# Performance work log

Measured on AMD Instinct MI355X. Metric: run time of the kernel, lower is better.

Reference implementation:

```python
"""Two-layer interleaved hybrid decoder trunk (causal).

Layer i uses token mixer (i mod 2): 0 -> multi-scale retention (chunkwise recurrent form),
1 -> forgetting attention (softmax attention with cumulative log-forget-gate bias).
Every layer: macaron half-step SwiGLU, token mixer, macaron half-step SwiGLU, then a
Gemma-3n style gated per-layer input embedding. Pre-RMSNorm everywhere, one final RMSNorm.

Inputs:
  x            (BATCH, SEQ, D_MODEL)
  p            (DEPTH, BATCH, SEQ, D_PLE)
  norm_w       (DEPTH, 4, D_MODEL)           gains: ffn1, mixer, ffn2, per-layer-input gate
  ffn_w_in     (DEPTH, 2, D_MODEL, 2*D_FF)   [gate | up] for the two half FFNs
  ffn_w_out    (DEPTH, 2, D_FF, D_MODEL)
  ret_w_in     (N_RET, D_MODEL, RET_IN)      [q | k | v | g]
  ret_gn_w     (N_RET, RET_HEADS, RET_DV)
  ret_w_out    (N_RET, RET_HEADS*RET_DV, D_MODEL)
  fox_w_in     (N_FOX, D_MODEL, FOX_IN)      [q | k | v | forget logits]
  fox_b_f      (N_FOX, FOX_HEADS)
  fox_w_out    (N_FOX, D_MODEL, D_MODEL)
  ple_w_proj   (DEPTH, D_PLE, D_MODEL)
  ple_w_gate   (DEPTH, D_MODEL, D_MODEL)
  final_norm_w (D_MODEL,)
Output: (BATCH, SEQ, D_MODEL)
"""
import jax, jax.numpy as jnp
from jax import lax

D_MODEL = 1024
BATCH = 8
SEQ = 4096
DEPTH = 2

N_MIXERS = 2
N_RET = (DEPTH + 1) // 2
N_FOX = DEPTH // 2
D_PLE = 256
D_FF = 2816
EPS = 1e-6
RET_DK = 256
RET_HEADS = D_MODEL // RET_DK
RET_DV = 2 * RET_DK
RET_CHUNK = 128
ROPE_BASE = 10000.0
RET_IN = RET_HEADS * (2 * RET_DK + 2 * RET_DV)
FOX_DH = 64
FOX_HEADS = D_MODEL // FOX_DH
FOX_BLOCK = 128
FOX_IN = 3 * FOX_HEADS * FOX_DH + FOX_HEADS


def rmsnorm(x, w):
    xf = x.astype(jnp.float32)
    y = xf * lax.rsqrt(jnp.mean(xf * xf, axis=-1, keepdims=True) + EPS)
    return (y * w.astype(jnp.float32)).astype(x.dtype)


def swiglu(x, w_in, w_out):
    g, u = jnp.split(x @ w_in, 2, axis=-1)
    return (jax.nn.silu(g) * u) @ w_out


def rotary(x, pos):
    half = x.shape[-1] // 2
    inv_freq = ROPE_BASE ** (-jnp.arange(half, dtype=jnp.float32) / half)
    ang = pos[:, None] * inv_freq[None, :]
    cos = jnp.cos(ang)[None, :, None, :]
    sin = jnp.sin(ang)[None, :, None, :]
    xf = x.astype(jnp.float32)
    x1, x2 = xf[..., :half], xf[..., half:]
    return jnp.concatenate([x1 * cos - x2 * sin, x1 * sin + x2 * cos], axis=-1).astype(x.dtype)


def retention(h, w_in, gn_w, w_out):
    B, S, _ = h.shape
    H, DK, DV, C = RET_HEADS, RET_DK, RET_DV, RET_CHUNK
    NC = S // C
    q, k, v, g = jnp.split(h @ w_in, [H * DK, 2 * H * DK, 2 * H * DK + H * DV], axis=-1)
    pos = jnp.arange(S, dtype=jnp.float32)
    q = rotary(q.reshape(B, S, H, DK), pos)
    k = rotary(k.reshape(B, S, H, DK), pos) * (DK ** -0.5)
    v = v.reshape(B, S, H, DV)
    log_gamma = jnp.log1p(-jnp.exp2(-5.0 - jnp.arange(H, dtype=jnp.float32)))
    idx = jnp.arange(C, dtype=jnp.float32)
    diff = idx[:, None] - idx[None, :]
    decay_intra = jnp.where(diff[None] >= 0,
                            jnp.exp(log_gamma[:, None, None] * jnp.maximum(diff, 0.0)[None]), 0.0)
    zeta = jnp.exp(log_gamma[:, None] * (C - 1 - idx)[None, :])
    xi = jnp.exp(log_gamma[:, None] * (idx + 1)[None, :]).T
    gamma_c = jnp.exp(log_gamma * C)

    def to_chunks(t):
        return t.reshape(B, NC, C, H, t.shape[-1]).transpose(1, 0, 2, 3, 4)

    def step(state, inp):
        qc, kc, vc = inp
        qf, kf, vf = (t.astype(jnp.float32) for t in (qc, kc, vc))
        s = jnp.einsum('bqhd,bkhd->bhqk', qf, kf) * decay_intra[None]
        inner = jnp.einsum('bhqk,bkhe->bqhe', s, vf)
        cross = jnp.einsum('bqhd,bhde->bqhe', qf, state) * xi[None, :, :, None]
        new_state = gamma_c[None, :, None, None] * state + jnp.einsum('bkhd,hk,bkhe->bhde', kf, zeta, vf)
        return new_state, (inner + cross).astype(qc.dtype)

    state0 = jnp.zeros((B, H, DK, DV), jnp.float32)
    _, o = lax.scan(step, state0, (to_chunks(q), to_chunks(k), to_chunks(v)))
    o = o.transpose(1, 0, 2, 3, 4).reshape(B, S, H, DV)
    o = rmsnorm(o, gn_w)
    y = jax.nn.silu(g) * o.reshape(B, S, H * DV)
    return y @ w_out


def forgetting_attention(h, w_in, b_f, w_out):
    B, S, D = h.shape
    H, DH, Q = FOX_HEADS, FOX_DH, FOX_BLOCK
    NB = S // Q
    q, k, v, fz = jnp.split(h @ w_in, [H * DH, 2 * H * DH, 3 * H * DH], axis=-1)
    q = q.reshape(B, S, H, DH).transpose(0, 2, 1, 3)
    k = k.reshape(B, S, H, DH).transpose(0, 2, 1, 3)
    v = v.reshape(B, S, H, DH).transpose(0, 2, 1, 3)
    log_f = jax.nn.log_sigmoid(fz.astype(jnp.float32) + b_f.astype(jnp.float32))
    c = jnp.cumsum(log_f, axis=1).transpose(0, 2, 1)
    kpos = jnp.arange(S)
    scale = DH ** -0.5

    def block(i):
        start = i * Q
        qb = lax.dynamic_slice_in_dim(q, start, Q, axis=2)
        cb = lax.dynamic_slice_in_dim(c, start, Q, axis=2)
        logits = (jnp.einsum('bhqd,bhkd->bhqk', qb, k).astype(jnp.float32) * scale
                  + cb[..., None] - c[:, :, None, :])
        qpos = start + jnp.arange(Q)
        logits = jnp.where((kpos[None, :] <= qpos[:, None])[None, None], logits, -jnp.inf)
        w = jax.nn.softmax(logits, axis=-1)
        return jnp.einsum('bhqk,bhkd->bhqd', w.astype(v.dtype), v)

    o = lax.map(block, jnp.arange(NB))
    o = o.transpose(1, 0, 3, 2, 4).reshape(B, S, H * DH)
    return o @ w_out


def setup_inputs(seed: int = 0) -> dict:
    key = jax.random.key(seed)
    ks = jax.random.split(key, 14)
    f32 = jnp.float32
    nrm = lambda k, shape, fan: jax.random.normal(k, shape, f32) * (fan ** -0.5)
    return {
        "x": jax.random.normal(ks[0], (BATCH, SEQ, D_MODEL), f32),
        "p": jax.random.normal(ks[1], (DEPTH, BATCH, SEQ, D_PLE), f32),
        "norm_w": 1.0 + 0.02 * jax.random.normal(ks[2], (DEPTH, 4, D_MODEL), f32),
        "ffn_w_in": nrm(ks[3], (DEPTH, 2, D_MODEL, 2 * D_FF), D_MODEL),
        "ffn_w_out": nrm(ks[4], (DEPTH, 2, D_FF, D_MODEL), D_FF),
        "ret_w_in": nrm(ks[5], (N_RET, D_MODEL, RET_IN), D_MODEL),
        "ret_gn_w": 1.0 + 0.02 * jax.random.normal(ks[6], (N_RET, RET_HEADS, RET_DV), f32),
        "ret_w_out": nrm(ks[7], (N_RET, RET_HEADS * RET_DV, D_MODEL), RET_HEADS * RET_DV),
        "fox_w_in": nrm(ks[8], (N_FOX, D_MODEL, FOX_IN), D_MODEL),
        "fox_b_f": jax.random.uniform(ks[9], (N_FOX, FOX_HEADS), f32, 1.0, 4.0),
        "fox_w_out": nrm(ks[10], (N_FOX, D_MODEL, D_MODEL), D_MODEL),
        "ple_w_proj": nrm(ks[11], (DEPTH, D_PLE, D_MODEL), D_PLE),
        "ple_w_gate": nrm(ks[12], (DEPTH, D_MODEL, D_MODEL), D_MODEL),
        "final_norm_w": 1.0 + 0.02 * jax.random.normal(ks[13], (D_MODEL,), f32),
    }


def reference(x, p, norm_w, ffn_w_in, ffn_w_out, ret_w_in, ret_gn_w, ret_w_out,
              fox_w_in, fox_b_f, fox_w_out, ple_w_proj, ple_w_gate, final_norm_w):
    h = x
    for i in range(DEPTH):
        nw = norm_w[i]
        h = h + 0.5 * swiglu(rmsnorm(h, nw[0]), ffn_w_in[i, 0], ffn_w_out[i, 0])
        hn = rmsnorm(h, nw[1])
        j = i // N_MIXERS
        if i % N_MIXERS == 0:
            h = h + retention(hn, ret_w_in[j], ret_gn_w[j], ret_w_out[j])
        else:
            h = h + forgetting_attention(hn, fox_w_in[j], fox_b_f[j], fox_w_out[j])
        h = h + 0.5 * swiglu(rmsnorm(h, nw[2]), ffn_w_in[i, 1], ffn_w_out[i, 1])
        gate = jax.nn.sigmoid(rmsnorm(h, nw[3]) @ ple_w_gate[i])
        h = h + gate * (p[i] @ ple_w_proj[i])
    return rmsnorm(h, final_norm_w)
```

## Files before the change

kernel.hip:

```cpp
#include <hip/hip_runtime.h>
#include <hip/hip_cooperative_groups.h>
#include <cstdio>
#include <cstdint>
namespace cg = cooperative_groups;
#define GAS __attribute__((address_space(1)))
#define LAS __attribute__((address_space(3)))
namespace pg8 {
#define PG8_LAS __attribute__((address_space(3)))
typedef unsigned short bf16_t;
typedef short bf16x8 __attribute__((ext_vector_type(8)));
typedef float f32x4 __attribute__((ext_vector_type(4)));
typedef unsigned u32x4 __attribute__((ext_vector_type(4)));
constexpr int BM = 256, BK = 64, HALF = 128, HTB = HALF * BK * 2  , STAGE_BYTES = 8 * HTB, NXCD = 8, WGM = 8;

__host__ __device__ __forceinline__ int lds_byte(int r, int c) { const int st = (r >> 4) * 2 + (c >> 5), rr = r & 15, cc = c & 31, ob = rr * 64 + cc * 2; return st * 1024 + (ob ^ (((ob >> 9) & 1) << 5)); }
__host__ __device__ __forceinline__ void stage_rc(int b, int& R, int& C) { const int st = b / 1024, sb = b % 1024, swz = sb ^ (((sb >> 9) & 1) << 5); R = (st >> 1) * 16 + swz / 64; C = (st & 1) * 32 + (swz % 64) / 2; }
__host__ __device__ __forceinline__ int perm32(int rho) { const int n = rho >> 4, i = rho & 15; return 8 * (i >> 2) + 4 * n + (i & 3); }

struct Unit { int pm, pn; };
struct Gemm { const bf16_t* A; const bf16_t* Bt; int M, N, K; };

struct StaticOrder {
    int nM, nN, nwg, G, c;
    __host__ __device__ void init(int M, int N, int G_, int c_) { nM = M / BM; nN = N / BM; nwg = nM * nN; G = G_; c = c_; }
    __host__ __device__ bool next(int i, Unit& u) const {
        const long L = (long)i * G + c; if (L >= nwg) return false;
        int wgid = (int)L; { const int q = nwg / NXCD, r = nwg % NXCD, xcd = wgid % NXCD, off = wgid / NXCD; wgid = (xcd < r ? xcd * (q + 1) : r * (q + 1) + (xcd - r) * q) + off; }
        const int nig = WGM * nN, gid = wgid / nig, fm = gid * WGM, gsz = (nM - fm) < WGM ? (nM - fm) : WGM;
        u.pm = fm + ((wgid % nig) % gsz); u.pn = (wgid % nig) / gsz; return true;
    }
    __device__ __forceinline__ void a_ready(const Unit&) const {}
    __device__ __forceinline__ void done(const Unit&) const {}
};
typedef float f32x2_t __attribute__((ext_vector_type(2))); typedef __bf16 bf16x2_t __attribute__((ext_vector_type(2)));
__device__ __forceinline__ unsigned cvt_pk_bf16(float lo, float hi) { const f32x2_t v = {lo, hi}; const bf16x2_t b = __builtin_convertvector(v, bf16x2_t); return __builtin_bit_cast(unsigned, b); }
__device__ __forceinline__ u32x4 pack8(const f32x4 v0, const f32x4 v1) { u32x4 w; w.x = cvt_pk_bf16(v0[0], v0[1]); w.y = cvt_pk_bf16(v0[2], v0[3]); w.z = cvt_pk_bf16(v1[0], v1[1]); w.w = cvt_pk_bf16(v1[2], v1[3]); return w; }
__device__ __forceinline__ float bflo(unsigned u) { return __uint_as_float(u << 16); }
__device__ __forceinline__ float bfhi(unsigned u) { return __uint_as_float(u & 0xffff0000u); }
__device__ __forceinline__ void unpack8(const u32x4 w, f32x4& v0, f32x4& v1) { v0 = (f32x4){bflo(w.x), bfhi(w.x), bflo(w.y), bfhi(w.y)}; v1 = (f32x4){bflo(w.z), bfhi(w.z), bflo(w.w), bfhi(w.w)}; }
__device__ __forceinline__ float sigm(float x) { return __builtin_amdgcn_rcpf(1.0f + __builtin_amdgcn_exp2f(-1.4426950408889634f * x)); }
__device__ __forceinline__ f32x4 silu4(const f32x4 x) { return (f32x4){x[0] * sigm(x[0]), x[1] * sigm(x[1]), x[2] * sigm(x[2]), x[3] * sigm(x[3])}; }
__device__ __forceinline__ f32x4 sigm4(const f32x4 x) { return (f32x4){sigm(x[0]), sigm(x[1]), sigm(x[2]), sigm(x[3])}; }
__device__ __forceinline__ float sum16(const float* p) { const f32x4* q = (const f32x4*)p; const f32x4 a = q[0], b = q[1], c = q[2], d = q[3];
    return (((a[0] + a[1]) + (a[2] + a[3])) + ((b[0] + b[1]) + (b[2] + b[3]))) + (((c[0] + c[1]) + (c[2] + c[3])) + ((d[0] + d[1]) + (d[2] + d[3]))); }
__device__ __forceinline__ float rinv_of(const float* ss, int r) { return 1.0f / sqrtf(sum16(ss + (size_t)r * 16) * (1.0f / 1024.0f) + 1e-6f); }
#define EPI_ARGS const f32x4 (&acc)[2][2][4][2], const Unit& u, int wr, int wc, int fr, int fq
#define EPI_ROWS(ai, m) (u.pm * BM + (ai) * HALF + wr * 64 + (m) * 16 + fr)

struct EpiSwiglu { static constexpr bool PERM = true, AFTER_DRAIN = false; bf16_t* act; const float* ss;
    __device__ __forceinline__ void operator()(EPI_ARGS) const {
        const int col0 = u.pn * HALF + wc * 32 + 8 * fq;
#pragma unroll
        for (int ai = 0; ai < 2; ++ai)
#pragma unroll
            for (int m = 0; m < 4; ++m) { const int r = EPI_ROWS(ai, m); const float ri = rinv_of(ss, r);
                const f32x4 a0 = silu4(acc[ai][0][m][0] * ri) * (acc[ai][1][m][0] * ri), a1 = silu4(acc[ai][0][m][1] * ri) * (acc[ai][1][m][1] * ri);
                *(u32x4*)(act + (size_t)r * 2816 + col0) = pack8(a0, a1); }
    }
};
struct EpiRes { static constexpr bool PERM = true, AFTER_DRAIN = false; const bf16_t* rin; bf16_t* rout; float* ssn; float scale;
    __device__ __forceinline__ void operator()(EPI_ARGS) const {
#pragma unroll
        for (int ai = 0; ai < 2; ++ai)
#pragma unroll
            for (int m = 0; m < 4; ++m) { const int r = EPI_ROWS(ai, m); float sq = 0.f;
#pragma unroll
                for (int bj = 0; bj < 2; ++bj) { const size_t off = (size_t)r * 1024 + u.pn * BM + bj * HALF + wc * 32 + 8 * fq;
                    f32x4 h0, h1; unpack8(*(const u32x4*)(rin + off), h0, h1);
                    const f32x4 v0 = h0 + acc[ai][bj][m][0] * scale, v1 = h1 + acc[ai][bj][m][1] * scale;
                    *(u32x4*)(rout + off) = pack8(v0, v1);
                    sq += (v0[0] * v0[0] + v0[1] * v0[1]) + (v0[2] * v0[2] + v0[3] * v0[3]) + (v1[0] * v1[0] + v1[1] * v1[1]) + (v1[2] * v1[2] + v1[3] * v1[3]); }
                sq += __shfl_xor(sq, 16); sq += __shfl_xor(sq, 32); if (fq == 0) ssn[(size_t)r * 16 + u.pn * 4 + wc] = sq; }
    }
};
template <bool F32OUT> struct EpiPle { static constexpr bool PERM = true, AFTER_DRAIN = false; const bf16_t* rin; bf16_t* rout; float* fout; float* ssn; const float* ss; const bf16_t* pp;
    __device__ __forceinline__ void operator()(EPI_ARGS) const {
#pragma unroll
        for (int ai = 0; ai < 2; ++ai)
#pragma unroll
            for (int m = 0; m < 4; ++m) { const int r = EPI_ROWS(ai, m); const float ri = rinv_of(ss, r); float sq = 0.f;
#pragma unroll
                for (int bj = 0; bj < 2; ++bj) { const size_t off = (size_t)r * 1024 + u.pn * BM + bj * HALF + wc * 32 + 8 * fq;
                    f32x4 p0, p1, h0, h1; unpack8(*(const u32x4*)(pp + off), p0, p1); unpack8(*(const u32x4*)(rin + off), h0, h1);
                    const f32x4 v0 = h0 + sigm4(acc[ai][bj][m][0] * ri) * p0, v1 = h1 + sigm4(acc[ai][bj][m][1] * ri) * p1;
                    if (F32OUT) { *(f32x4*)(fout + off) = v0; *(f32x4*)(fout + off + 4) = v1; }
                    else { *(u32x4*)(rout + off) = pack8(v0, v1);
                        sq += (v0[0] * v0[0] + v0[1] * v0[1]) + (v0[2] * v0[2] + v0[3] * v0[3]) + (v1[0] * v1[0] + v1[1] * v1[1]) + (v1[2] * v1[2] + v1[3] * v1[3]); } }
                if (!F32OUT) { sq += __shfl_xor(sq, 16); sq += __shfl_xor(sq, 32); if (fq == 0) ssn[(size_t)r * 16 + u.pn * 4 + wc] = sq; } }
    }
};
struct EpiPlain { static constexpr bool PERM = true, AFTER_DRAIN = false; bf16_t* O; int ldc; const float* ss; int split_cols; size_t split_stride; float scale0;
    __device__ __forceinline__ void operator()(EPI_ARGS) const {
        int colt = u.pn * BM; bf16_t* base = O; float sc = 1.f;
        if (split_cols) { const int t = colt / split_cols; base += (size_t)t * split_stride; colt -= t * split_cols; if (t == 0) sc = scale0; }
        const int col0 = colt + wc * 32 + 8 * fq;
#pragma unroll
        for (int ai = 0; ai < 2; ++ai)
#pragma unroll
            for (int m = 0; m < 4; ++m) { const int r = EPI_ROWS(ai, m); const float ri = (ss ? rinv_of(ss, r) : 1.0f) * sc;
#pragma unroll
                for (int bj = 0; bj < 2; ++bj) *(u32x4*)(base + (size_t)r * ldc + col0 + bj * HALF) = pack8(acc[ai][bj][m][0] * ri, acc[ai][bj][m][1] * ri); }
    }
};
struct EpiRetIn { static constexpr bool PERM = true, AFTER_DRAIN = false; bf16_t* Qt; bf16_t* Kt; bf16_t* V; const float* ss; const float* rope  ;
    __device__ __forceinline__ void operator()(EPI_ARGS) const {
        const int pn = u.pn;
        if (pn >= 8) {
            const int col0 = (pn - 8) * BM + wc * 32 + 8 * fq;
#pragma unroll
            for (int ai = 0; ai < 2; ++ai)
#pragma unroll
                for (int m = 0; m < 4; ++m) { const int r = EPI_ROWS(ai, m); const float ri = rinv_of(ss, r);
#pragma unroll
                    for (int bj = 0; bj < 2; ++bj) *(u32x4*)(V + (size_t)r * 2048 + col0 + bj * HALF) = pack8(acc[ai][bj][m][0] * ri, acc[ai][bj][m][1] * ri); }
            return;
        }
        const bool isk = pn >= 4; const int hd = pn & 3; bf16_t* outp = isk ? Kt : Qt;
        const float lg = log2f(1.0f - exp2f(-5.0f - (float)hd));
        const int j0 = wc * 32 + 8 * fq;
#pragma unroll
        for (int ai = 0; ai < 2; ++ai)
#pragma unroll
            for (int m = 0; m < 4; ++m) { const int r = EPI_ROWS(ai, m); const int pos = r & 4095; const float e1 = (float)((pos & 63) + 1) * lg;
                const float f = rinv_of(ss, r) * (isk ? 0.0625f * exp2f(-e1) : exp2f(e1));
                const f32x4* cs = (const f32x4*)(rope + ((size_t)pos * 128 + j0) * 2);
                const f32x4 c01 = cs[0], c23 = cs[1], c45 = cs[2], c67 = cs[3];
                const f32x4 x10 = acc[ai][0][m][0] * f, x11 = acc[ai][0][m][1] * f, x20 = acc[ai][1][m][0] * f, x21 = acc[ai][1][m][1] * f;
                const f32x4 cc0 = (f32x4){c01[0], c01[2], c23[0], c23[2]}, sn0 = (f32x4){c01[1], c01[3], c23[1], c23[3]};
                const f32x4 cc1 = (f32x4){c45[0], c45[2], c67[0], c67[2]}, sn1 = (f32x4){c45[1], c45[3], c67[1], c67[3]};
                const f32x4 y10 = x10 * cc0 - x20 * sn0, y11 = x11 * cc1 - x21 * sn1, y20 = x10 * sn0 + x20 * cc0, y21 = x11 * sn1 + x21 * cc1;
                bf16_t* rowp = outp + (size_t)r * 1024 + hd * 256 + j0;
                *(u32x4*)(rowp) = pack8(y10, y11); *(u32x4*)(rowp + HALF) = pack8(y20, y21); }
    }
};
struct EpiRetGate { static constexpr bool PERM = true, AFTER_DRAIN = false; bf16_t* Y; const float* ss; const float* hss; const float* gnw;
    __device__ __forceinline__ void operator()(EPI_ARGS) const {
        const int hd = u.pn >> 1;
#pragma unroll
        for (int ai = 0; ai < 2; ++ai)
#pragma unroll
            for (int m = 0; m < 4; ++m) { const int r = EPI_ROWS(ai, m); const float ri = rinv_of(ss, r); const float hr = 1.0f / sqrtf(sum16(hss + ((size_t)r * 4 + hd) * 16) * (1.0f / 512.0f) + 1e-6f);
#pragma unroll
                for (int bj = 0; bj < 2; ++bj) { const int c = u.pn * BM + bj * HALF + wc * 32 + 8 * fq; bf16_t* p = Y + (size_t)r * 2048 + c;
                    f32x4 o0, o1; unpack8(*(const u32x4*)p, o0, o1);
                    const f32x4 g0 = *(const f32x4*)(gnw + c) * hr, g1 = *(const f32x4*)(gnw + c + 4) * hr;
                    *(u32x4*)p = pack8(silu4(acc[ai][bj][m][0] * ri) * o0 * g0, silu4(acc[ai][bj][m][1] * ri) * o1 * g1); }
            }
    }
};
template <class Epi, class Sched, bool ALIGN_EPI = false, bool SP2 = false>
__device__ __forceinline__ void gemm_phase(PG8_LAS unsigned char* lds, const Gemm g, const Sched& S, const Epi& E) {
    int tid_ = threadIdx.x; asm volatile("" : "+v"(tid_));
    const int tid = tid_, wid = __builtin_amdgcn_readfirstlane(tid >> 6), lane = tid & 63, wr = wid >> 2, wc = wid & 3, fr = lane & 15, fq = lane >> 4;
    const int K = g.K, nt = K / BK;
    unsigned voffA[2], voffB[2];
#pragma unroll
    for (int i = 0; i < 2; ++i) { int R, C; stage_rc(tid * 16 + i * 8192, R, C); const int Rb = Epi::PERM ? ((R & ~31) + perm32(R & 31)) : R;
        voffA[i] = (unsigned)(R * K + C) * 2u; voffB[i] = (unsigned)(Rb * K + C) * 2u; }
    const size_t kstep = (size_t)(BK * 2);
    const size_t hstep = (size_t)HALF * K * 2;
    const size_t tstep = 2 * hstep;
    const unsigned ldsw = (unsigned)wid * 1024u;
    const int aoff = lds_byte(wr * 64 + fr, fq * 8), boff = lds_byte(wc * 32 + fr, fq * 8);
#define PG8_SA(b, h) (((b) * 2 + (h)) * HTB)
#define PG8_SB(b, h) ((4 + (b) * 2 + (h)) * HTB)
#define PG8_STAGE(bufoff, gbase, voff) do { _Pragma("unroll") for (int _i = 0; _i < 2; ++_i) \
        __builtin_amdgcn_global_load_lds((const unsigned*)((const char*)(gbase) + (voff)[_i]), (PG8_LAS unsigned*)(lds + (bufoff) + ldsw + _i * 8192), 16, 0, 0); } while (0)
#define PG8_LDA(dst, b, h) do { _Pragma("unroll") for (int m = 0; m < 4; ++m) _Pragma("unroll") for (int k = 0; k < 2; ++k) dst[m][k] = *(const PG8_LAS bf16x8*)(lds + PG8_SA(b, h) + aoff + m * 2048 + k * 1024); } while (0)
#define PG8_LDB(dst, b, h) do { _Pragma("unroll") for (int n = 0; n < 2; ++n) _Pragma("unroll") for (int k = 0; k < 2; ++k) dst[n][k] = *(const PG8_LAS bf16x8*)(lds + PG8_SB(b, h) + boff + n * 2048 + k * 1024); } while (0)
#define PG8_MMA(ai, bj, At, Bt) do { __builtin_amdgcn_s_setprio(1); _Pragma("unroll") for (int m = 0; m < 4; ++m) _Pragma("unroll") for (int n = 0; n < 2; ++n) _Pragma("unroll") for (int k = 0; k < 2; ++k) \
        acc[ai][bj][m][n] = __builtin_amdgcn_mfma_f32_16x16x32_bf16(Bt[n][k], At[m][k], acc[ai][bj][m][n], 0, 0, 0); __builtin_amdgcn_s_setprio(0); } while (0)
#define PG8_WAIT_V(n) asm volatile("s_waitcnt vmcnt(" #n ")" ::: "memory")
#define PG8_WAIT_L(n) asm volatile("s_waitcnt lgkmcnt(" #n ")" ::: "memory")
#define PG8_BAR __builtin_amdgcn_s_barrier()
#define PG8_SCHED __builtin_amdgcn_sched_barrier(0)
    Unit cur, nxt; int ui = 0;
    if (!S.next(0, cur)) return;
    f32x4 acc[2][2][4][2];
#pragma unroll
    for (int a = 0; a < 2; ++a)
#pragma unroll
        for (int b = 0; b < 2; ++b)
#pragma unroll
            for (int m = 0; m < 4; ++m)
#pragma unroll
                for (int n = 0; n < 2; ++n) acc[a][b][m][n] = (f32x4){0.f, 0.f, 0.f, 0.f};
    bf16x8 At[4][2], B0[2][2], B1[2][2];
    const char* cA = (const char*)g.A + (size_t)cur.pm * tstep; const char* cB = (const char*)g.Bt + (size_t)cur.pn * tstep;
    S.a_ready(cur);
    if constexpr (SP2) {
        PG8_STAGE(PG8_SB(0, 0), cB, voffB); PG8_STAGE(PG8_SB(0, 1), cB + hstep, voffB); PG8_STAGE(PG8_SA(0, 0), cA, voffA); PG8_STAGE(PG8_SA(0, 1), cA + hstep, voffA);
        if (wr == 1) PG8_BAR;
        PG8_WAIT_V(2); PG8_BAR;
        PG8_STAGE(PG8_SB(1, 0), cB + kstep, voffB); PG8_STAGE(PG8_SA(1, 0), cA + kstep, voffA); PG8_STAGE(PG8_SB(1, 1), cB + hstep + kstep, voffB);
        PG8_WAIT_V(6); PG8_BAR;
    } else {
        PG8_STAGE(PG8_SB(0, 0), cB, voffB); PG8_STAGE(PG8_SA(0, 0), cA, voffA); PG8_STAGE(PG8_SB(0, 1), cB + hstep, voffB); PG8_STAGE(PG8_SA(0, 1), cA + hstep, voffA);
        if (wr == 1) PG8_BAR;
        PG8_WAIT_V(4); PG8_BAR;
        PG8_STAGE(PG8_SB(1, 0), cB + kstep, voffB); PG8_STAGE(PG8_SA(1, 0), cA + kstep, voffA); PG8_STAGE(PG8_SB(1, 1), cB + hstep + kstep, voffB);
        PG8_WAIT_V(6); PG8_BAR;
    }
    for (;;) {
        const bool has_next = S.next(ui + 1, nxt);
        const char* nA = has_next ? (const char*)g.A + (size_t)nxt.pm * tstep : cA; const char* nB = has_next ? (const char*)g.Bt + (size_t)nxt.pn * tstep : cB;
        for (int t = 0; t < nt; t += 2) {
            const bool last = (t == nt - 2);
            const char* a1 = cA + (size_t)(t + 1) * kstep;
            const char* a2 = last ? nA : cA + (size_t)(t + 2) * kstep; const char* b2 = last ? nB : cB + (size_t)(t + 2) * kstep;
            const char* a3 = a2 + kstep; const char* b3 = b2 + kstep;
            if (last && has_next) S.a_ready(nxt);
            if constexpr (SP2) {
            PG8_LDB(B0, 0, 0); PG8_LDB(B1, 0, 1); PG8_SCHED; PG8_LDA(At, 0, 0); PG8_STAGE(PG8_SA(1, 1), a1 + hstep, voffA);
            PG8_WAIT_V(8); PG8_WAIT_L(0); PG8_BAR; PG8_MMA(0, 0, At, B0); PG8_MMA(0, 1, At, B1); PG8_BAR; PG8_SCHED;
            PG8_LDA(At, 0, 1); PG8_STAGE(PG8_SB(0, 0), b2, voffB); PG8_STAGE(PG8_SB(0, 1), b2 + hstep, voffB); PG8_STAGE(PG8_SA(0, 0), a2, voffA);
            PG8_WAIT_V(8); PG8_WAIT_L(0); PG8_BAR; PG8_MMA(1, 0, At, B0); PG8_MMA(1, 1, At, B1); PG8_BAR; PG8_SCHED;
            PG8_LDB(B0, 1, 0); PG8_LDB(B1, 1, 1); PG8_SCHED; PG8_LDA(At, 1, 0); PG8_STAGE(PG8_SA(0, 1), a2 + hstep, voffA);
            PG8_WAIT_V(8); PG8_WAIT_L(0); PG8_BAR; PG8_MMA(0, 0, At, B0); PG8_MMA(0, 1, At, B1); PG8_BAR; PG8_SCHED;
            PG8_LDA(At, 1, 1); PG8_STAGE(PG8_SB(1, 0), b3, voffB); PG8_STAGE(PG8_SB(1, 1), b3 + hstep, voffB); PG8_STAGE(PG8_SA(1, 0), a3, voffA);
            PG8_WAIT_V(8); PG8_WAIT_L(0); PG8_BAR; PG8_MMA(1, 0, At, B0); PG8_MMA(1, 1, At, B1); PG8_BAR; PG8_SCHED;
            } else {
            PG8_LDB(B0, 0, 0); PG8_SCHED; PG8_LDA(At, 0, 0); PG8_STAGE(PG8_SA(1, 1), a1 + hstep, voffA);
            PG8_WAIT_L(8); PG8_BAR; PG8_WAIT_L(0); PG8_MMA(0, 0, At, B0); PG8_BAR; PG8_SCHED;
            PG8_LDB(B1, 0, 1); PG8_STAGE(PG8_SB(0, 0), b2, voffB);
            PG8_BAR; PG8_WAIT_L(0); PG8_MMA(0, 1, At, B1); PG8_BAR;
            PG8_LDA(At, 0, 1); PG8_STAGE(PG8_SA(0, 0), a2, voffA);
            PG8_BAR; PG8_WAIT_L(0); PG8_MMA(1, 0, At, B0); PG8_BAR; PG8_SCHED;
            PG8_STAGE(PG8_SB(0, 1), b2 + hstep, voffB);
            PG8_WAIT_V(6); PG8_BAR; PG8_MMA(1, 1, At, B1); PG8_BAR;
            PG8_LDB(B0, 1, 0); PG8_SCHED; PG8_LDA(At, 1, 0); PG8_STAGE(PG8_SA(0, 1), a2 + hstep, voffA);
            PG8_WAIT_L(8); PG8_BAR; PG8_WAIT_L(0); PG8_MMA(0, 0, At, B0); PG8_BAR; PG8_SCHED;
            PG8_LDB(B1, 1, 1); PG8_STAGE(PG8_SB(1, 0), b3, voffB);
            PG8_BAR; PG8_WAIT_L(0); PG8_MMA(0, 1, At, B1); PG8_BAR;
            PG8_LDA(At, 1, 1); PG8_STAGE(PG8_SA(1, 0), a3, voffA);
            PG8_BAR; PG8_WAIT_L(0); PG8_MMA(1, 0, At, B0); PG8_BAR; PG8_SCHED;
            PG8_STAGE(PG8_SB(1, 1), b3 + hstep, voffB);
            PG8_WAIT_V(6); PG8_BAR; PG8_MMA(1, 1, At, B1); PG8_BAR;
            }
        }
        if constexpr (ALIGN_EPI) { if (wr == 0) PG8_BAR; }
        if constexpr (!Epi::AFTER_DRAIN) { E(acc, cur, wr, wc, fr, fq); S.done(cur); }
        if (!has_next) break;
#pragma unroll
        for (int a = 0; a < 2; ++a)
#pragma unroll
            for (int b = 0; b < 2; ++b)
#pragma unroll
                for (int m = 0; m < 4; ++m)
#pragma unroll
                    for (int n = 0; n < 2; ++n) acc[a][b][m][n] = (f32x4){0.f, 0.f, 0.f, 0.f};
        cur = nxt; cA = nA; cB = nB; ++ui;
        if constexpr (ALIGN_EPI) { if (wr == 1) PG8_BAR; }
    }
    PG8_WAIT_V(0);
    if constexpr (!ALIGN_EPI) { if (wr == 0) PG8_BAR; }
    PG8_BAR;
    if constexpr (Epi::AFTER_DRAIN) { E.fused(acc, cur, wr, wc, fr, fq, lds, wid, lane); S.done(cur); }
#undef PG8_SA
#undef PG8_SB
#undef PG8_STAGE
#undef PG8_LDA
#undef PG8_LDB
#undef PG8_MMA
#undef PG8_WAIT_V
#undef PG8_WAIT_L
#undef PG8_BAR
#undef PG8_SCHED
}
}
#include <hip/hip_bf16.h>
#include <cmath>
namespace attn_body {
using bf16=__hip_bfloat16;
using bf16x8=__attribute__((ext_vector_type(8)))short;
using s16x4=__attribute__((ext_vector_type(4)))short;
using f32x16=__attribute__((ext_vector_type(16)))float;
using u32x4=__attribute__((ext_vector_type(4)))unsigned;
constexpr int BATCH=8,NHEAD=16,SEQ=4096,D=64,DM=NHEAD*D;
constexpr int NW=8,QBLK=32,QB=QBLK*NW,KVBLK=64,NQB=SEQ/QB;
constexpr int ATTN_PITCH=DM, ATTN_UNIT_ROWS=QB;
__device__ __forceinline__ int crow(int r,int hi){return (r&3)+8*(r>>2)+4*hi;}
#define SBAR() __builtin_amdgcn_sched_barrier(0)
__device__ __forceinline__ void cmask(f32x16&p0,f32x16&p1,int jb,int qrel,int hi){
  const float NEG=-INFINITY; int kb=64*jb+4*hi;
  #pragma unroll
  for(int r=0;r<16;++r){int kv=kb+(r&3)+8*(r>>2); if(kv>qrel)p0[r]=NEG; if(kv+32>qrel)p1[r]=NEG;}
}

constexpr int NSLOT=3, SLOTB=8192;
typedef float f32x4_t __attribute__((ext_vector_type(4)));
constexpr int LDS_K=0, LDS_V=NSLOT*SLOTB, LDS_WS=2*NSLOT*SLOTB, LDS_OST=LDS_WS+NW*64*4, LDS_NB=LDS_OST+NW*4096, LDS_BYTES=LDS_NB+SEQ*4;
constexpr float C2=0.125f*1.4426950408889634f;
__device__ __forceinline__ void glds16(const void*gsrc,unsigned lds_dst){unsigned keep;
  asm volatile("s_mov_b32 %0, m0\n\ts_mov_b32 m0, %2\n\ts_nop 0\n\tglobal_load_lds_dwordx4 %1, off\n\ts_mov_b32 m0, %0":"=&s"(keep):"v"(gsrc),"s"(lds_dst):"memory");}
__device__ __forceinline__ float max3f(float a,float b,float c){float r;asm("v_max3_f32 %0, %1, %2, %3":"=v"(r):"v"(a),"v"(b),"v"(c));return r;}
__device__ __forceinline__ float max2f(float a,float b){float r;asm("v_max_f32_e32 %0, %1, %2":"=v"(r):"v"(a),"v"(b));return r;}
__device__ __forceinline__ float fadd_s(float a,float b){float r;asm("v_add_f32_e32 %0, %1, %2":"=v"(r):"v"(a),"v"(b));return r;}
__device__ __forceinline__ float fsub_s(float a,float b){float r;asm("v_sub_f32_e32 %0, %1, %2":"=v"(r):"v"(a),"v"(b));return r;}
typedef float f32x2_t __attribute__((ext_vector_type(2))); typedef __bf16 bf16x2_t __attribute__((ext_vector_type(2)));
__device__ __forceinline__ unsigned cvtpk_s(float lo,float hi){f32x2_t v={lo,hi};bf16x2_t b=__builtin_convertvector(v,bf16x2_t);return __builtin_bit_cast(unsigned,b);}
#define WAIT_BAR(N) asm volatile("s_waitcnt vmcnt(" #N ") lgkmcnt(0)\n\ts_barrier":::"memory")

__device__ __forceinline__ void qkt(f32x16&p0,f32x16&p1,const char*Kslot,const bf16x8*qr,int r32,int hi){
  const char*kb=Kslot+hi*1024+r32*16;
  #pragma unroll
  for(int d0=0;d0<4;++d0){
    const bf16x8 b0=*reinterpret_cast<const bf16x8*>(kb+d0*2048);
    const bf16x8 b1=*reinterpret_cast<const bf16x8*>(kb+d0*2048+512);
    p0=__builtin_amdgcn_mfma_f32_32x32x16_bf16(b0,qr[d0],p0,0,0,0);p1=__builtin_amdgcn_mfma_f32_32x32x16_bf16(b1,qr[d0],p1,0,0,0);}
}
typedef __attribute__((address_space(3))) const char* lds_cptr;
typedef short v4i16_t __attribute__((ext_vector_type(4)));
__device__ __forceinline__ void kload8(bf16x8*kf,lds_cptr kp){
  kf[0]=*(const __attribute__((address_space(3))) bf16x8*)(kp);      kf[1]=*(const __attribute__((address_space(3))) bf16x8*)(kp+512);
  kf[2]=*(const __attribute__((address_space(3))) bf16x8*)(kp+2048); kf[3]=*(const __attribute__((address_space(3))) bf16x8*)(kp+2560);
  kf[4]=*(const __attribute__((address_space(3))) bf16x8*)(kp+4096); kf[5]=*(const __attribute__((address_space(3))) bf16x8*)(kp+4608);
  kf[6]=*(const __attribute__((address_space(3))) bf16x8*)(kp+6144); kf[7]=*(const __attribute__((address_space(3))) bf16x8*)(kp+6656);
}
__device__ __forceinline__ void kload2(bf16x8*kf,lds_cptr kp,int j){ kf[2*j]=*(const __attribute__((address_space(3))) bf16x8*)(kp+j*2048); kf[2*j+1]=*(const __attribute__((address_space(3))) bf16x8*)(kp+j*2048+512); }
__device__ __forceinline__ s16x4 vtr(lds_cptr p){ return __builtin_bit_cast(s16x4,__builtin_amdgcn_ds_read_tr16_b64_v4i16((__attribute__((address_space(3))) v4i16_t*)p)); }
__device__ __forceinline__ float rowmax(const f32x16&p0,const f32x16&p1){
  float a=max3f(p0[0],p0[1],p1[0]),b=max3f(p0[2],p0[3],p1[1]);a=max3f(a,p1[2],p1[3]);
  #pragma unroll
  for(int r=4;r<16;r+=4){a=max3f(a,p0[r],p0[r+1]);b=max3f(b,p0[r+2],p0[r+3]);a=max3f(a,p1[r],p1[r+1]);b=max3f(b,p1[r+2],p1[r+3]);}
  const float m=max2f(a,b);
  auto rr=__builtin_amdgcn_permlane32_swap(__float_as_uint(m),__float_as_uint(m),false,false);
  return max2f(__uint_as_float(rr[0]),__uint_as_float(rr[1]));
}
__device__ __forceinline__ void pv(f32x16*o,int vb,bf16x8 pa0,bf16x8 pa1,bf16x8 pa2,bf16x8 pa3){
  #pragma unroll
  for(int d0=0;d0<2;++d0){s16x4 lo[4],hi[4];
    #pragma unroll
    for(int ks=0;ks<4;++ks){
      asm volatile("ds_read_b64_tr_b16 %0,%1 offset:%c2":"=&v"(lo[ks]):"v"(vb),"i"(d0*4096+ks*1024):"memory");
      asm volatile("ds_read_b64_tr_b16 %0,%1 offset:%c2":"=&v"(hi[ks]):"v"(vb),"i"(d0*4096+ks*1024+512):"memory");}
    asm volatile("s_waitcnt lgkmcnt(0)":::"memory");SBAR();
    #define PK(k) (bf16x8){lo[k][0],lo[k][1],lo[k][2],lo[k][3],hi[k][0],hi[k][1],hi[k][2],hi[k][3]}
    o[d0]=__builtin_amdgcn_mfma_f32_32x32x16_bf16(pa0,PK(0),o[d0],0,0,0);
    o[d0]=__builtin_amdgcn_mfma_f32_32x32x16_bf16(pa1,PK(1),o[d0],0,0,0);
    o[d0]=__builtin_amdgcn_mfma_f32_32x32x16_bf16(pa2,PK(2),o[d0],0,0,0);
    o[d0]=__builtin_amdgcn_mfma_f32_32x32x16_bf16(pa3,PK(3),o[d0],0,0,0);
    #undef PK
  }
}

#ifndef ATTN_STORE16
#define ATTN_STORE16(p,v) (*(u32x4*)(p)=(v))
#endif
template<int THRL> __device__ __forceinline__ void attn_unit(int b,int h,int qb,const bf16*Q,const bf16*__restrict__ K,const bf16*__restrict__ V,bf16*O,char*shm,bool live){
  const __attribute__((address_space(3))) float* nbp=(const __attribute__((address_space(3))) float*)(lds_cptr)(shm+LDS_NB);
  #define BIASC(C0,C1,t) do{ const __attribute__((address_space(3))) float* bp_=nbp+(t)*64+4*hi; \
    _Pragma("unroll") for(int g_=0;g_<4;++g_){ const f32x4_t a_=*(const __attribute__((address_space(3))) f32x4_t*)(bp_+8*g_); const f32x4_t b_=*(const __attribute__((address_space(3))) f32x4_t*)(bp_+32+8*g_); \
      C0[4*g_]=a_[0]-mhat;C0[4*g_+1]=a_[1]-mhat;C0[4*g_+2]=a_[2]-mhat;C0[4*g_+3]=a_[3]-mhat; C1[4*g_]=b_[0]-mhat;C1[4*g_+1]=b_[1]-mhat;C1[4*g_+2]=b_[2]-mhat;C1[4*g_+3]=b_[3]-mhat; } }while(0)

  int tid_=threadIdx.x; asm volatile("":"+v"(tid_)); const int tid=tid_,lane=tid&63,r32=lane&31,hi=lane>>5; const int wid=__builtin_amdgcn_readfirstlane(tid>>6);
  const long rowbase=(long)b*SEQ; const int q0=qb*QB;
  const bf16*Qw=Q+(rowbase+q0+wid*QBLK)*DM+h*D;
  const bf16*Kh=K+rowbase*DM+h*D,*Vh=V+rowbase*DM+h*D;
  const unsigned lds0=(unsigned)(uintptr_t)shm;
  float*wsf=(float*)(shm+LDS_WS)+wid*64;
  const bf16*ksrc=Kh+(long)lane*DM+wid*8;
  const bf16*vsrc=Vh+(long)(16*(wid&3)+(lane>>2))*DM+(wid>>2)*32+(lane&3)*8;
  const unsigned kdst=lds0+LDS_K+wid*1024, vdst=lds0+LDS_V+wid*1024;
  #define DMA_K(t,slot) glds16(ksrc+(long)(t)*KVBLK*DM,(unsigned)__builtin_amdgcn_readfirstlane(kdst+(slot)))
  #define DMA_V(t,slot) glds16(vsrc+(long)(t)*KVBLK*DM,(unsigned)__builtin_amdgcn_readfirstlane(vdst+(slot)))
  const int vb0=(int)(lds0+LDS_V)+((lane>>4)&1)*32+(lane&3)*8+(4*hi+((lane&15)>>2))*64;
  const char*Kbase=shm+LDS_K; bf16x8 kf[8];
  const lds_cptr shm3=(lds_cptr)shm; const lds_cptr kp0=shm3+LDS_K+hi*1024+r32*16; const lds_cptr vp0=shm3+LDS_V+((lane>>4)&1)*32+(lane&3)*8+(4*hi+((lane&15)>>2))*64;
  const int NT=(q0+QB)/KVBLK;
  DMA_K(0,0);DMA_V(0,0);DMA_K(1,SLOTB);
  bf16x8 qr[4];
  #pragma unroll
  for(int d0=0;d0<4;++d0)qr[d0]=*reinterpret_cast<const bf16x8*>(&Qw[(long)r32*DM+d0*16+hi*8]);
  float mhat=0.f,l_reg=0.f;f32x16 o[2];o[0]=f32x16{};o[1]=f32x16{};
  const int qrel=wid*QBLK+r32;
  #define CMASK(P0,P1,t) do{int jb_=(t)-(NT-4); if(jb_>=0)cmask(P0,P1,jb_,qrel,hi);}while(0)
  bool resc=false;
  #define START(P0,P1) do{ const float rm=rowmax(P0,P1); resc=false; \
    { const float dl=rm; mhat=fadd_s(mhat,dl); \
      _Pragma("unroll") for(int r=0;r<16;++r){P0[r]=fsub_s(P0[r],dl);P1[r]=fsub_s(P1[r],dl);} \
      } \
    _Pragma("unroll") for(int r=0;r<16;++r)P0[r]=__builtin_amdgcn_exp2f(P0[r]); }while(0)
  #define RESC() do{ if(resc){ asm volatile("s_waitcnt lgkmcnt(0)":::"memory"); \
      _Pragma("unroll") for(int d_=0;d_<2;++d_) _Pragma("unroll") for(int r=0;r<16;++r)o[d_][r]*=wsf[crow(r,hi)]; } }while(0)
  f32x16 pA0,pA1,pB0,pB1;
  int sl_prev=0,sl_cur=0,sl_next=SLOTB;
  #define ROT() do{sl_prev=sl_cur;sl_cur=sl_next;sl_next=(sl_next==(NSLOT-1)*SLOTB)?0:sl_next+SLOTB;}while(0)
  DMA_K(2,2*SLOTB);
  WAIT_BAR(3);
  BIASC(pA0,pA1,0); qkt(pA0,pA1,Kbase,qr,r32,hi);asm volatile("s_nop 15\n\ts_nop 7":"+v"(pA0),"+v"(pA1));CMASK(pA0,pA1,0);
  START(pA0,pA1);
  _Pragma("unroll") for(int r=0;r<16;++r)pA1[r]=__builtin_amdgcn_exp2f(pA1[r]);
  BIASC(pB0,pB1,1);
  WAIT_BAR(0);
  DMA_K(3,0);DMA_V(1,SLOTB);
  ROT();
  kload8(kf,kp0+sl_cur);
  WAIT_BAR(2);
  s16x4 vlo[8],vhi[8]; u32x4 pw0,pw1,pw2,pw3;
  #define PKW(P,B) cvtpk_s(P[B],P[B+1])
  #define PAF(k) __builtin_bit_cast(bf16x8,pw##k)
  #define VFR(i) (bf16x8){vlo[i][0],vlo[i][1],vlo[i][2],vlo[i][3],vhi[i][0],vhi[i][1],vhi[i][2],vhi[i][3]}
  #define PIN(x) asm volatile("":"+v"(x))
  #define MX3(a,b,c) __builtin_fmaxf(__builtin_fmaxf((a),(b)),(c))
  #define GAPA(MF,A0,A1,A2,A3,W0,W1,PW) do{ MF; sacc+=A0; sacc+=A1; sacc+=A2; sacc+=A3; PIN(sacc); W0; W1; PIN(PW); SBAR(); }while(0)
  #define EX(v) __builtin_amdgcn_exp2f(v)
  #define GAPB(MF,X,B,Z) do{ MF; X[B]=EX(X[B]); X[B+1]=EX(X[B+1]); X[B+2]=EX(X[B+2]); X[B+3]=EX(X[B+3]); PIN(X); Z[B]-=mhat; Z[B+1]-=mhat; Z[B+2]-=mhat; Z[B+3]-=mhat; PIN(Z); SBAR(); }while(0)
  #define BIASLD(Z0,Z1,t) do{ const __attribute__((address_space(3))) float* bp_=nbp+(t)*64+4*hi; \
    _Pragma("unroll") for(int g_=0;g_<4;++g_){ const f32x4_t a_=*(const __attribute__((address_space(3))) f32x4_t*)(bp_+8*g_); const f32x4_t b_=*(const __attribute__((address_space(3))) f32x4_t*)(bp_+32+8*g_); \
      Z0[4*g_]=a_[0];Z0[4*g_+1]=a_[1];Z0[4*g_+2]=a_[2];Z0[4*g_+3]=a_[3]; Z1[4*g_]=b_[0];Z1[4*g_+1]=b_[1];Z1[4*g_+2]=b_[2];Z1[4*g_+3]=b_[3]; } }while(0)
  #define VRD(i) do{ vlo[i]=vtr(vp_+(((i)>>2)*4096+((i)&3)*1024)); vhi[i]=vtr(vp_+(((i)>>2)*4096+((i)&3)*1024+512)); }while(0)
  #define KRD(G,j) do{ if(G){ kload2(kf,kp0+sl_next,j); SBAR(); } }while(0)
  #define STEP(C0,C1,P0,P1,t,GK,GV,GL) do{ SBAR(); \
    const lds_cptr vp_=vp0+sl_prev; \
    VRD(0); SBAR(); float sacc=(P0[0]+P0[1]); \
    GAPA(C0=__builtin_amdgcn_mfma_f32_32x32x16_bf16(kf[0],qr[0],C0,0,0,0), P0[2],P0[3],P0[4],P0[5],     pw0[0]=PKW(P0,0), pw0[1]=PKW(P0,2), pw0); \
    VRD(4); SBAR(); GAPA(C1=__builtin_amdgcn_mfma_f32_32x32x16_bf16(kf[1],qr[0],C1,0,0,0), P0[6],P0[7],P0[8],P0[9],     pw0[2]=PKW(P0,4), pw0[3]=PKW(P0,6), pw0); \
    VRD(1); SBAR(); GAPA(C0=__builtin_amdgcn_mfma_f32_32x32x16_bf16(kf[2],qr[1],C0,0,0,0),   P0[10],P0[11],P0[12],P0[13], pw1[0]=PKW(P0,8), pw1[1]=PKW(P0,10), pw1); \
    VRD(5); SBAR(); GAPA(C1=__builtin_amdgcn_mfma_f32_32x32x16_bf16(kf[3],qr[1],C1,0,0,0),   P0[14],P0[15],P1[0],P1[1],   pw1[2]=PKW(P0,12),pw1[3]=PKW(P0,14), pw1); \
    VRD(2); SBAR(); GAPA(C0=__builtin_amdgcn_mfma_f32_32x32x16_bf16(kf[4],qr[2],C0,0,0,0),   P1[2],P1[3],P1[4],P1[5],     pw2[0]=PKW(P1,0), pw2[1]=PKW(P1,2), pw2); \
    VRD(6); SBAR(); GAPA(C1=__builtin_amdgcn_mfma_f32_32x32x16_bf16(kf[5],qr[2],C1,0,0,0),   P1[6],P1[7],P1[8],P1[9],     pw2[2]=PKW(P1,4), pw2[3]=PKW(P1,6), pw2); \
    VRD(3); SBAR(); GAPA(C0=__builtin_amdgcn_mfma_f32_32x32x16_bf16(kf[6],qr[3],C0,0,0,0),   P1[10],P1[11],P1[12],P1[13], pw3[0]=PKW(P1,8), pw3[1]=PKW(P1,10), pw3); \
    VRD(7); SBAR(); GAPA(C1=__builtin_amdgcn_mfma_f32_32x32x16_bf16(kf[7],qr[3],C1,0,0,0),   P1[14],P1[15],0.f,0.f,       pw3[2]=PKW(P1,12),pw3[3]=PKW(P1,14), pw3); \
    l_reg+=sacc; \
    if(GK){DMA_K((t)+3,sl_cur);} if(GV){DMA_V((t)+1,sl_next);} \
    CMASK(C0,C1,t); \
    { float a=MX3(C0[0],C0[1],C1[0]),b=MX3(C0[2],C0[3],C1[1]); a=MX3(a,C1[2],C1[3]); \
      _Pragma("unroll") for(int r=4;r<16;r+=4){a=MX3(a,C0[r],C0[r+1]);b=MX3(b,C0[r+2],C0[r+3]);a=MX3(a,C1[r],C1[r+1]);b=MX3(b,C1[r+2],C1[r+3]);} \
      float rm=__builtin_fmaxf(a,b); { auto rr=__builtin_amdgcn_permlane32_swap(__float_as_uint(rm),__float_as_uint(rm),false,false); rm=__builtin_fmaxf(__uint_as_float(rr[0]),__uint_as_float(rr[1])); } \
      resc=false; \
      if(__builtin_expect(__any(rm>(float)THRL),0)){ const float dl=__builtin_fmaxf(rm,0.f); mhat+=dl; \
        _Pragma("unroll") for(int r=0;r<16;++r){C0[r]-=dl;C1[r]-=dl;} \
        const float f=__builtin_amdgcn_exp2f(-dl); l_reg*=f; if(hi==0)wsf[r32]=f; resc=true; } } \
    SBAR(); BIASLD(P0,P1,(t)+1); SBAR(); \
    GAPB(o[0]=__builtin_amdgcn_mfma_f32_32x32x16_bf16(PAF(0),VFR(0),o[0],0,0,0), C0,0,P0); \
    GAPB(o[1]=__builtin_amdgcn_mfma_f32_32x32x16_bf16(PAF(0),VFR(4),o[1],0,0,0), C0,4,P0); \
    KRD(GL,0); GAPB(o[0]=__builtin_amdgcn_mfma_f32_32x32x16_bf16(PAF(1),VFR(1),o[0],0,0,0), C0,8,P0); \
    KRD(GL,1); GAPB(o[1]=__builtin_amdgcn_mfma_f32_32x32x16_bf16(PAF(1),VFR(5),o[1],0,0,0), C0,12,P0); \
    KRD(GL,2); GAPB(o[0]=__builtin_amdgcn_mfma_f32_32x32x16_bf16(PAF(2),VFR(2),o[0],0,0,0), C1,0,P1); \
    KRD(GL,3); GAPB(o[1]=__builtin_amdgcn_mfma_f32_32x32x16_bf16(PAF(2),VFR(6),o[1],0,0,0), C1,4,P1); \
    GAPB(o[0]=__builtin_amdgcn_mfma_f32_32x32x16_bf16(PAF(3),VFR(3),o[0],0,0,0), C1,8,P1); \
    GAPB(o[1]=__builtin_amdgcn_mfma_f32_32x32x16_bf16(PAF(3),VFR(7),o[1],0,0,0), C1,12,P1); \
    }while(0)
  int t=1;
  #undef CMASK
  #define CMASK(P0,P1,t) do{}while(0)
  for(;t+5<NT;t+=2){
    STEP(pB0,pB1,pA0,pA1,t,true,true,true);     WAIT_BAR(2); RESC(); ROT();
    STEP(pA0,pA1,pB0,pB1,t+1,true,true,true);   WAIT_BAR(2); RESC(); ROT();
  }
  #undef CMASK
  #define CMASK(P0,P1,t) do{int jb_=(t)-(NT-4); if(jb_>=0)cmask(P0,P1,jb_,qrel,hi);}while(0)
  #define ENDW(tt) do{ if((tt)+3<NT){WAIT_BAR(2);} else if((tt)+2<NT){WAIT_BAR(1);} else {WAIT_BAR(0);} }while(0)
  for(;t+1<NT;t+=2){
    STEP(pB0,pB1,pA0,pA1,t,(t+3<NT),(t+1<NT),(t+1<NT));       ENDW(t);   RESC(); ROT();
    STEP(pA0,pA1,pB0,pB1,t+1,(t+4<NT),(t+2<NT),(t+2<NT));     ENDW(t+1); RESC(); ROT();
  }
  STEP(pB0,pB1,pA0,pA1,NT-1,false,false,false); RESC();
  { float sacc=pB0[0]+pB0[1]; _Pragma("unroll") for(int r=2;r<16;++r)sacc+=pB0[r]; _Pragma("unroll") for(int r=0;r<16;++r)sacc+=pB1[r]; l_reg+=sacc;
    pw0=(u32x4){PKW(pB0,0),PKW(pB0,2),PKW(pB0,4),PKW(pB0,6)};pw1=(u32x4){PKW(pB0,8),PKW(pB0,10),PKW(pB0,12),PKW(pB0,14)};pw2=(u32x4){PKW(pB1,0),PKW(pB1,2),PKW(pB1,4),PKW(pB1,6)};pw3=(u32x4){PKW(pB1,8),PKW(pB1,10),PKW(pB1,12),PKW(pB1,14)};
    SBAR(); pv(o,vb0+sl_cur,PAF(0),PAF(1),PAF(2),PAF(3)); }
  #undef PKW
  #undef PAF
  #undef VFR
  #undef PIN
  #undef MX3
  #undef GAPA
  #undef GAPB
  #undef BIASLD
  #undef EX
  #undef VRD
  #undef KRD
  #undef STEP
  #undef ENDW
  {auto rr=__builtin_amdgcn_permlane32_swap(__float_as_uint(l_reg),__float_as_uint(l_reg),false,false);l_reg=__uint_as_float(rr[0])+__uint_as_float(rr[1]);}
  if(hi==0)wsf[32+r32]=l_reg;asm volatile("s_waitcnt lgkmcnt(0)":::"memory");
  float rli[16];
  #pragma unroll
  for(int r=0;r<16;++r)rli[r]=__builtin_amdgcn_rcpf(wsf[32+crow(r,hi)]);
  bf16*Ow=O+(rowbase+q0+wid*QBLK)*DM+h*D;
  { bf16*stg=(bf16*)(shm+LDS_OST)+wid*2048;
    #pragma unroll
    for(int r=0;r<16;++r){const int orow=crow(r,hi);
      #pragma unroll
      for(int d0=0;d0<2;++d0)stg[orow*64+d0*32+r32]=__float2bfloat16(o[d0][r]*rli[r]);}
    asm volatile("s_waitcnt lgkmcnt(0)":::"memory");
    #pragma unroll
    for(int i=0;i<4;++i){const int row=i*8+(lane>>3),ch=lane&7; const u32x4 v=*(const u32x4*)(stg+row*64+ch*8); if(live){ATTN_STORE16(Ow+(long)row*DM+ch*8,v);}} }
  asm volatile("s_waitcnt lgkmcnt(0)\n\ts_barrier":::"memory");
  #undef BIASC
  #undef DMA_K
  #undef DMA_V
  #undef CMASK
  #undef START
  #undef RESC
  #undef ROT
}
constexpr int ATTN_LDS_BYTES=LDS_BYTES;
struct AttnTensors { const bf16* Q; const bf16* K; const bf16* V; bf16* O; };
struct AttnUnit { int bh; int qb; };
struct StaticOrder {
  int vcu;
  __device__ __forceinline__ explicit StaticOrder(int grid,int block):vcu((block%8)*(grid/8)+block/8){}
  __device__ __forceinline__ bool next(int i,AttnUnit&u)const{ if(i>=8)return false; const int p=vcu&1; u.bh=vcu>>1; const int base=4*(i>>1); u.qb=(i&1)?base+3-p:base+p; return true; }
  __device__ __forceinline__ void a_ready(const AttnUnit&)const{}
  __device__ __forceinline__ void done(const AttnUnit&)const{}
};
template<class Sched,int THRL=8> __device__ __forceinline__ void attn_phase(char*lds,const AttnTensors&T,const Sched&S,bool live=true){
  AttnUnit u;
  for(int i=0;S.next(i,u);++i){ S.a_ready(u); attn_unit<THRL>(u.bh/NHEAD,u.bh%NHEAD,u.qb,T.Q,T.K,T.V,T.O,lds,live); S.done(u); }
}
#undef SBAR
#undef WAIT_BAR
}
#define XB_TMO      128
#define XB_XCNT(j)  (256  + 64 * (j))
#define XB_XSUB(j)  (1280 + 64 * (j))
#define XB_XGEN(j)  (2304 + 64 * (j))
#define XB_TOP      3328
#define XB_TOPGEN   3392
#define XCD_BAR_WORDS 3456
#define XB_SPIN_CAP (1u << 18)

__device__ __forceinline__ unsigned xb_ld(unsigned* p)              { return __hip_atomic_load(p, __ATOMIC_RELAXED, __HIP_MEMORY_SCOPE_AGENT); }
__device__ __forceinline__ unsigned xb_add(unsigned* p, unsigned v) { return __hip_atomic_fetch_add(p, v, __ATOMIC_RELAXED, __HIP_MEMORY_SCOPE_AGENT); }
__device__ __forceinline__ unsigned xb_xcc_id() { return (unsigned)__builtin_amdgcn_s_getreg((3 << 11) | 20) & 0xFu; }
#define XB_SPIN(cond, bar) do { unsigned _sp = 0; while (cond) { __builtin_amdgcn_s_sleep(1); \
    if ((++_sp & 255u) == 0u) { if (xb_ld(&(bar)[XB_TMO])) break; if (_sp > XB_SPIN_CAP) { atomicAdd(&(bar)[XB_TMO], 1u); break; } } } } while (0)

struct XcdBarrier {
    unsigned* bar; unsigned x;
    volatile LAS unsigned* st;
};

__device__ __forceinline__ XcdBarrier xcd_barrier_post(unsigned* bar, volatile LAS unsigned* st) {
    XcdBarrier b; b.bar = bar; b.x = xb_xcc_id(); b.st = st;
    if (threadIdx.x == 0) (void)xb_add(&bar[XB_XCNT(b.x)], 1u);
    return b;
}
__device__ __forceinline__ void xcd_barrier_complete(unsigned* bar, unsigned x, unsigned& nloc, unsigned& nx) {
    const unsigned G = gridDim.x * gridDim.y * gridDim.z;
    unsigned sum, cnt, mine, sp = 0u;
    for (;;) {
        sum = 0u; cnt = 0u; mine = 0u;
#pragma unroll
        for (unsigned j = 0; j < 16; ++j) { const unsigned c = xb_ld(&bar[XB_XCNT(j)]); sum += c; cnt += (c > 0u) ? 1u : 0u; mine = (j == x) ? c : mine; }
        if (sum == G) break;
        __builtin_amdgcn_s_sleep(1);
        if ((++sp & 255u) == 0u) { if (xb_ld(&bar[XB_TMO])) break; if (sp > XB_SPIN_CAP) { atomicAdd(&bar[XB_TMO], 1u); break; } }
    }
    nloc = mine > 0u ? mine : 1u; nx = cnt > 0u ? cnt : 1u;
}

__device__ __forceinline__ void xcd_barrier(const XcdBarrier& b) {
    asm volatile("s_waitcnt vmcnt(0)" ::: "memory");
    __syncthreads();
    if (threadIdx.x == 0) {
        unsigned* bar = b.bar;
        __builtin_amdgcn_s_waitcnt(0);
        unsigned nloc = b.st[0], nx = b.st[1];
        if (nloc == 0u) { xcd_barrier_complete(bar, b.x, nloc, nx); b.st[0] = nloc; b.st[1] = nx; }
        const unsigned old = xb_add(&bar[XB_XSUB(b.x)], 1u);
        const unsigned gen = old / nloc;
        if (old + 1u == (gen + 1u) * nloc) {
            __builtin_amdgcn_fence(__ATOMIC_RELEASE, "agent");
            asm volatile("s_waitcnt vmcnt(0)" ::: "memory");
            const unsigned og = xb_add(&bar[XB_TOP], 1u);
            const unsigned tg = og / nx;
            if (og + 1u == (tg + 1u) * nx) xb_add(&bar[XB_TOPGEN], 1u);
            else XB_SPIN(xb_ld(&bar[XB_TOPGEN]) == tg, bar);
            __builtin_amdgcn_fence(__ATOMIC_ACQUIRE, "agent");
            xb_add(&bar[XB_XGEN(b.x)], 1u);
            asm volatile("s_waitcnt vmcnt(0)" ::: "memory");
        } else {
            XB_SPIN(xb_ld(&bar[XB_XGEN(b.x)]) == gen, bar);
            __builtin_amdgcn_fence(__ATOMIC_ACQUIRE, "agent");
            asm volatile("s_waitcnt vmcnt(0)" ::: "memory");
        }
    }
    __syncthreads();
}
constexpr int BATCH = 8, SEQ = 4096, DM = 1024, T = BATCH * SEQ, DFF = 2816, DPLE = 256;
constexpr int NWAVES = 8;
typedef unsigned short bf16;
typedef unsigned v4u __attribute__((ext_vector_type(4)));
typedef unsigned v2u __attribute__((ext_vector_type(2)));
typedef float f32x4 __attribute__((ext_vector_type(4)));
typedef short bf16x8 __attribute__((ext_vector_type(8)));
typedef short v4i16 __attribute__((ext_vector_type(4)));
__device__ __forceinline__ unsigned f2bf(float f) { unsigned u = __builtin_bit_cast(unsigned, f); return (u + 0x7fffu + ((u >> 16) & 1u)) >> 16; }
__device__ __forceinline__ unsigned pk2(float lo, float hi) { return f2bf(lo) | (f2bf(hi) << 16); }

constexpr size_t MiB = 1u << 20;
constexpr size_t WS_SS = 456 * MiB;
constexpr size_t WS_HSS = 474 * MiB;
constexpr size_t WS_BAR = 1856 * 1024;
constexpr size_t WS_LOGF = 2 * MiB;
constexpr size_t WS_ROPE = 4 * MiB;
constexpr size_t WS_WFFI = 8 * MiB;
constexpr size_t WS_WFFO = 52 * MiB;
constexpr size_t WS_WRIN = 74 * MiB;
constexpr size_t WS_WRG = 82 * MiB;
constexpr size_t WS_WRO = 86 * MiB;
constexpr size_t WS_WFIN = 90 * MiB;
constexpr size_t WS_WFZ = 96 * MiB;
constexpr size_t WS_WFO = 97 * MiB;
constexpr size_t WS_WPG = 99 * MiB;
constexpr size_t WS_WPP = 103 * MiB;
constexpr size_t WS_HB = 104 * MiB;
constexpr size_t WS_PB = 168 * MiB;
constexpr size_t WS_POOL = 200 * MiB;
constexpr size_t WS_END = 482 * MiB;
constexpr int LDS_BYTES = 147456, RING_BYTES = 131072;

namespace ret {
constexpr int KP = 528, VP = 144, PPI = 144;
constexpr int L_K = 0, L_V = L_K + 2 * 64 * KP, L_P = L_V + 2 * 64 * VP, L_ST = L_P + 64 * PPI, L_END = L_ST + 64 * KP;
static_assert(L_END <= RING_BYTES, "retention LDS");
#define MFMA16(a, b, c) __builtin_amdgcn_mfma_f32_16x16x32_bf16((a), (b), (c), 0, 0, 0)
__device__ __forceinline__ bf16x8 trfrag(const LAS char* p, int pitch) {
    const v4i16 lo = __builtin_amdgcn_ds_read_tr16_b64_v4i16((LAS v4i16*)p), hi = __builtin_amdgcn_ds_read_tr16_b64_v4i16((LAS v4i16*)(p + 4 * pitch));
    return (bf16x8){lo[0], lo[1], lo[2], lo[3], hi[0], hi[1], hi[2], hi[3]};
}
__device__ __forceinline__ v2u pk4(const f32x4 v) { return (v2u){pg8::cvt_pk_bf16(v[0], v[1]), pg8::cvt_pk_bf16(v[2], v[3])}; }
__device__ __forceinline__ void ret_phase(LAS char* L, const bf16* Qt, const bf16* Kt, bf16* VO, float* hss, int vcu, bool live = true) {
    int tid_ = threadIdx.x; asm volatile("" : "+v"(tid_));
    const int tid = tid_, lane = tid & 63, w = __builtin_amdgcn_readfirstlane(tid >> 6), m16 = lane & 15, g = lane >> 4, q4 = m16 >> 2, p4 = lane & 3;
    const int ib = w >> 1, half = w & 1;
    const int bh = vcu >> 3, es = vcu & 7, b = bh >> 2, h = bh & 3;
    const float lg = log2f(1.0f - exp2f(-5.0f - (float)h)), gC = exp2f(64.0f * lg);
    const size_t tok0 = (size_t)b * SEQ;
    const bf16* kbase = Kt + tok0 * 1024 + h * 256 + (size_t)(tid >> 5) * 1024 + (tid & 31) * 8;
    const bf16* vbase = VO + tok0 * 2048 + h * 512 + es * 64 + (size_t)(tid >> 3) * 2048 + (tid & 7) * 8;
    const bf16* qbase = Qt + tok0 * 1024 + h * 256 + (size_t)(16 * ib + m16) * 1024 + 8 * g;
    for (int i = tid; i < 64 * KP / 16; i += 512) *(LAS v4u*)(L + L_ST + 16 * i) = (v4u){0u, 0u, 0u, 0u};
    f32x4 st[2][4];
#pragma unroll
    for (int a = 0; a < 2; ++a)
#pragma unroll
        for (int e = 0; e < 4; ++e) st[a][e] = (f32x4){0.f, 0.f, 0.f, 0.f};
    v4u kreg[4], vreg; bf16x8 qn[8];
#define RET_LOADKV(c) do { _Pragma("unroll") for (int u_ = 0; u_ < 4; ++u_) kreg[u_] = *(const v4u*)(kbase + (size_t)((c) * 64 + 16 * u_) * 1024); \
        vreg = *(const v4u*)(vbase + (size_t)(c) * 64 * 2048); } while (0)
#define RET_LOADQ(c) do { _Pragma("unroll") for (int s_ = 0; s_ < 8; ++s_) qn[s_] = *(const bf16x8*)(qbase + (size_t)(c) * 64 * 1024 + 32 * s_); } while (0)
#define RET_STAGE(bf) do { _Pragma("unroll") for (int u_ = 0; u_ < 4; ++u_) *(LAS v4u*)(L + L_K + (bf) * 64 * KP + ((tid >> 5) + 16 * u_) * KP + (tid & 31) * 16) = kreg[u_]; \
        *(LAS v4u*)(L + L_V + (bf) * 64 * VP + (tid >> 3) * VP + (tid & 7) * 16) = vreg; } while (0)
    v2u opk[2]; float osq = 0.f; opk[0] = (v2u){0u, 0u}; opk[1] = (v2u){0u, 0u};
#define RET_OSTORE(c) do { const size_t tok_ = tok0 + (size_t)(c) * 64 + 16 * ib + m16; if (live) { \
        *(v2u*)(VO + tok_ * 2048 + h * 512 + es * 64 + 16 * (2 * half) + 4 * g) = opk[0]; *(v2u*)(VO + tok_ * 2048 + h * 512 + es * 64 + 16 * (2 * half + 1) + 4 * g) = opk[1]; \
        if (g == 0) hss[(tok_ * 4 + h) * 16 + es * 2 + half] = osq; } } while (0)
    RET_LOADKV(0); RET_LOADQ(0);
    RET_STAGE(0);
    RET_LOADKV(1);
    const int troff_k = (8 * g + q4) * KP + 8 * p4, troff_v = (8 * g + q4) * VP + 8 * p4;
    for (int c = 0; c < 64; ++c) {
        const LAS char* LK = L + L_K + (c & 1) * 64 * KP; const LAS char* LV = L + L_V + (c & 1) * 64 * VP;
        bf16x8 qf[8];
#pragma unroll
        for (int s = 0; s < 8; ++s) qf[s] = qn[s];
        __syncthreads();
        if (c + 1 < 64) { RET_STAGE((c + 1) & 1); RET_LOADQ(c + 1); if (c + 2 < 64) RET_LOADKV(c + 2); }
        if (c > 0) RET_OSTORE(c - 1);
        bf16x8 fr0[8], fr1[8];
#pragma unroll
        for (int s = 0; s < 8; ++s) { fr0[s] = *(const LAS bf16x8*)(LK + (16 * (2 * half) + m16) * KP + (32 * s + 8 * g) * 2); fr1[s] = *(const LAS bf16x8*)(LK + (16 * (2 * half + 1) + m16) * KP + (32 * s + 8 * g) * 2); }
        __builtin_amdgcn_sched_barrier(0);
        f32x4 sab[2]; sab[0] = (f32x4){0.f, 0.f, 0.f, 0.f}; sab[1] = (f32x4){0.f, 0.f, 0.f, 0.f};
#pragma unroll
        for (int s = 0; s < 8; ++s) { sab[0] = MFMA16(fr0[s], qf[s], sab[0]); sab[1] = MFMA16(fr1[s], qf[s], sab[1]); }
#pragma unroll
        for (int s = 0; s < 8; ++s) { fr0[s] = *(const LAS bf16x8*)(L + L_ST + (16 * (2 * half) + m16) * KP + (32 * s + 8 * g) * 2); fr1[s] = *(const LAS bf16x8*)(L + L_ST + (16 * (2 * half + 1) + m16) * KP + (32 * s + 8 * g) * 2); }
        __builtin_amdgcn_sched_barrier(0);
#pragma unroll
        for (int jj = 0; jj < 2; ++jj) { const int jb = 2 * half + jj; const f32x4 sa = sab[jj];
            const int il = 16 * ib + m16, j0 = 16 * jb + 4 * g;
            const f32x4 sm = (f32x4){(j0 + 0 <= il) ? sa[0] : 0.f, (j0 + 1 <= il) ? sa[1] : 0.f, (j0 + 2 <= il) ? sa[2] : 0.f, (j0 + 3 <= il) ? sa[3] : 0.f};
            *(LAS v2u*)(L + L_P + il * PPI + j0 * 2) = pk4(sm); }
        f32x4 oa[2]; oa[0] = (f32x4){0.f, 0.f, 0.f, 0.f}; oa[1] = (f32x4){0.f, 0.f, 0.f, 0.f};
#pragma unroll
        for (int s = 0; s < 8; ++s) { oa[0] = MFMA16(fr0[s], qf[s], oa[0]); oa[1] = MFMA16(fr1[s], qf[s], oa[1]); }
        __syncthreads();
        bf16x8 vt[2][4];
#pragma unroll
        for (int ks = 0; ks < 2; ++ks)
#pragma unroll
            for (int eb = 0; eb < 4; ++eb) vt[ks][eb] = trfrag(LV + (32 * ks) * VP + (16 * eb) * 2 + troff_v, VP);
#pragma unroll
        for (int ks = 0; ks < 2; ++ks) { const bf16x8 pf = *(const LAS bf16x8*)(L + L_P + (16 * ib + m16) * PPI + (32 * ks + 8 * g) * 2);
            if (half == 0) { oa[0] = MFMA16(vt[ks][0], pf, oa[0]); oa[1] = MFMA16(vt[ks][1], pf, oa[1]); }
            else           { oa[0] = MFMA16(vt[ks][2], pf, oa[0]); oa[1] = MFMA16(vt[ks][3], pf, oa[1]); } }
        { float sq = 0.f;
#pragma unroll
            for (int ee = 0; ee < 2; ++ee) { const f32x4 o = oa[ee]; sq += (o[0] * o[0] + o[1] * o[1]) + (o[2] * o[2] + o[3] * o[3]); opk[ee] = pk4(o); }
            sq += __shfl_xor(sq, 16); sq += __shfl_xor(sq, 32); osq = sq; }
#pragma unroll
        for (int ks = 0; ks < 2; ++ks)
#pragma unroll
            for (int dd = 0; dd < 2; ++dd) { const bf16x8 kt = trfrag(LK + (32 * ks) * KP + (16 * (2 * w + dd)) * 2 + troff_k, KP);
#pragma unroll
                for (int eb = 0; eb < 4; ++eb) st[dd][eb] = MFMA16(kt, vt[ks][eb], st[dd][eb]); }
#pragma unroll
        for (int dd = 0; dd < 2; ++dd)
#pragma unroll
            for (int eb = 0; eb < 4; ++eb) { st[dd][eb] = st[dd][eb] * gC;
                *(LAS v2u*)(L + L_ST + (16 * eb + m16) * KP + (16 * (2 * w + dd) + 4 * g) * 2) = pk4(st[dd][eb]); }
    }
    RET_OSTORE(63);
    __syncthreads();
#undef RET_OSTORE
#undef RET_LOADKV
#undef RET_LOADQ
#undef RET_STAGE
}
}

struct Args { const float* in[14]; float* out; unsigned char* ws; };
struct Frame { LAS unsigned char* lds; int tid, lane, wave, vcu, G; };

__device__ __forceinline__ float wave_sum(float v) {
#pragma unroll
    for (int o = 1; o < 64; o <<= 1) v += __shfl_xor(v, o);
    return v;
}
__device__ __forceinline__ void prep_item(const float* W, int K, int Nsrc, bf16* WT, int rows, int mode, int coloff, const float* ks, LAS float* scr, int item, int lane) {
    const int nblk = rows / 32, kb = item / nblk, nb = item % nblk, k0 = 64 * kb, n0 = 32 * nb;
    const int src0 = mode ? (((n0 >> 7) & 1) * DFF + 128 * (n0 >> 8) + (n0 & 127)) : (coloff + n0);
    float wv[32];
#pragma unroll
    for (int i = 0; i < 32; ++i) { const int kk = 2 * i + (lane >> 5); wv[i] = __builtin_nontemporal_load(W + (size_t)(k0 + kk) * Nsrc + src0 + (lane & 31)); }
#pragma unroll
    for (int i = 0; i < 32; ++i) { const int kk = 2 * i + (lane >> 5); scr[kk * 33 + (lane & 31)] = wv[i]; }
    asm volatile("s_waitcnt lgkmcnt(0)" ::: "memory");
    const int c = lane & 7;
    float sc[8];
#pragma unroll
    for (int x = 0; x < 8; ++x) sc[x] = ks ? ks[k0 + 8 * c + x] : 1.0f;
#pragma unroll
    for (int j = 0; j < 4; ++j) { const int n = (lane >> 3) + 8 * j; const LAS float* s = scr + (8 * c) * 33 + n;
        v4u o; o.x = pk2(s[0 * 33] * sc[0], s[1 * 33] * sc[1]); o.y = pk2(s[2 * 33] * sc[2], s[3 * 33] * sc[3]); o.z = pk2(s[4 * 33] * sc[4], s[5 * 33] * sc[5]); o.w = pk2(s[6 * 33] * sc[6], s[7 * 33] * sc[7]);
        *(v4u*)(WT + (size_t)(n0 + n) * K + k0 + 8 * c) = o; }
    asm volatile("s_waitcnt lgkmcnt(0)" ::: "memory");
}
#define PREP(Wp, K_, Nsrc_, WTp, rows_, mode_, coloff_, ksp) do { const int nit_ = ((K_) / 64) * ((rows_) / 32); \
    for (int it_ = gw; it_ < nit_; it_ += NGW) prep_item((Wp), (K_), (Nsrc_), (WTp), (rows_), (mode_), (coloff_), (ksp), scr, it_, F.lane); } while (0)

typedef const volatile __attribute__((address_space(4))) unsigned long long* kargp_t;
#define KARG(i) ((unsigned long long)(*((kargp_t)__builtin_amdgcn_kernarg_segment_ptr() + (i))))
#define KIN(i) ((const float*)(const GAS float*)KARG(i))
#define KOUT ((float*)(GAS float*)KARG(14))
#define KWS ((unsigned char*)(GAS unsigned char*)KARG(15))
#define SEAM() do { XcdBarrier b_; b_.bar = (unsigned*)(KWS + WS_BAR); b_.x = xb_xcc_id(); b_.st = (volatile LAS unsigned*)(F.lds + RING_BYTES) + 8; xcd_barrier(b_); } while (0)
#define GEMM_PHASE(EpiT, Aop, Bop, N_, K_, Eobj) do { pg8::Gemm g_{(const pg8::bf16_t*)(Aop), (const pg8::bf16_t*)(Bop), T, (N_), (K_)}; pg8::StaticOrder S_; S_.init(T, (N_), F.G, (int)blockIdx.x); \
        pg8::gemm_phase<EpiT, pg8::StaticOrder, true, true>(F.lds, g_, S_, (Eobj)); } while (0)

__device__ __forceinline__ void p0_prologue(const Frame& F) {
    unsigned char* ws = KWS;
    const float* norm_w = KIN(2);
    float* SS = (float*)(ws + WS_SS); float* HSS = (float*)(ws + WS_HSS);
    const int gw = F.vcu * NWAVES + F.wave, NGW = F.G * NWAVES, gtid = gw * 64 + F.lane, NGT = NGW * 64;
    LAS float* scr = (LAS float*)(F.lds + F.wave * 16384);
    { float* ROPE = (float*)(ws + WS_ROPE);
      for (int i = gtid; i < 4096 * 128; i += NGT) { const int pos = i >> 7, j = i & 127;
        const float inv = exp2f(-(float)j * (13.287712379549449f / 128.0f)); const float ang = (float)pos * inv;
        double tr = (double)ang * 0.15915494309189535; tr -= rint(tr); const float tf = (float)tr;
        ROPE[2 * i] = __builtin_amdgcn_cosf(tf); ROPE[2 * i + 1] = __builtin_amdgcn_sinf(tf); } }
    { const float* x = KIN(0); bf16* HB = (bf16*)(ws + WS_HB);
      for (int m = gw; m < T / 2; m += NGW) {
        f32x4 v[2][4];
#pragma unroll
        for (int rr = 0; rr < 2; ++rr)
#pragma unroll
            for (int j = 0; j < 4; ++j) v[rr][j] = __builtin_nontemporal_load((const f32x4*)(x + (size_t)(m + rr * (T / 2)) * DM) + F.lane + 64 * j);
#pragma unroll
        for (int rr = 0; rr < 2; ++rr) { float s = 0.f; unsigned long long* o8 = (unsigned long long*)(HB + (size_t)(m + rr * (T / 2)) * DM) + F.lane;
#pragma unroll
            for (int j = 0; j < 4; ++j) { const f32x4 q = v[rr][j]; s += (q.x * q.x + q.y * q.y) + (q.z * q.z + q.w * q.w); o8[64 * j] = (unsigned long long)pk2(q.x, q.y) | ((unsigned long long)pk2(q.z, q.w) << 32); }
            s = wave_sum(s); if (F.lane < 16) SS[(size_t)(m + rr * (T / 2)) * 16 + F.lane] = F.lane == 0 ? s : 0.f; } } }
    { const float* pin = KIN(1); bf16* PB = (bf16*)(ws + WS_PB);
      for (int i = gtid; i < 2 * T * DPLE / 16; i += NGT) { f32x4 v[4];
#pragma unroll
        for (int j = 0; j < 4; ++j) v[j] = __builtin_nontemporal_load((const f32x4*)pin + (size_t)j * (2 * T * DPLE / 16) + i);
#pragma unroll
        for (int j = 0; j < 4; ++j) ((unsigned long long*)PB)[(size_t)j * (2 * T * DPLE / 16) + i] = (unsigned long long)pk2(v[j].x, v[j].y) | ((unsigned long long)pk2(v[j].z, v[j].w) << 32); } }
    { const float* fox_w_in = KIN(8); bf16* WFZ = (bf16*)(ws + WS_WFZ);
      for (int i = gtid; i < 16 * 1024; i += NGT) { const int n = i >> 10, k = i & 1023; WFZ[i] = (bf16)f2bf(fox_w_in[(size_t)k * 3088 + 3072 + n] * norm_w[(4 + 1) * DM + k]); } }
#pragma unroll 1
    for (int fi = 0; fi < 4; ++fi) { const int li = fi >> 1, f = fi & 1;
        PREP(KIN(3) + (size_t)fi * DM * 2 * DFF, DM, 2 * DFF, (bf16*)(ws + WS_WFFI) + (size_t)fi * 2 * DFF * DM, 2 * DFF, 1, 0, norm_w + (li * 4 + (f ? 2 : 0)) * DM);
        PREP(KIN(4) + (size_t)fi * DFF * DM, DFF, DM, (bf16*)(ws + WS_WFFO) + (size_t)fi * DM * DFF, DM, 0, 0, (const float*)nullptr); }
    PREP(KIN(5), DM, 6144, (bf16*)(ws + WS_WRIN), 4096, 0, 0, norm_w + 1 * DM);
    PREP(KIN(5), DM, 6144, (bf16*)(ws + WS_WRG), 2048, 0, 4096, norm_w + 1 * DM);
    PREP(KIN(7), 2048, DM, (bf16*)(ws + WS_WRO), DM, 0, 0, (const float*)nullptr);
    PREP(KIN(8), DM, 3088, (bf16*)(ws + WS_WFIN), 3072, 0, 0, norm_w + (4 + 1) * DM);
    PREP(KIN(10), DM, DM, (bf16*)(ws + WS_WFO), DM, 0, 0, (const float*)nullptr);
#pragma unroll 1
    for (int li = 0; li < 2; ++li) {
        PREP(KIN(12) + (size_t)li * DM * DM, DM, DM, (bf16*)(ws + WS_WPG) + (size_t)li * DM * DM, DM, 0, 0, norm_w + (li * 4 + 3) * DM);
        PREP(KIN(11) + (size_t)li * DPLE * DM, DPLE, DM, (bf16*)(ws + WS_WPP) + (size_t)li * DM * DPLE, DM, 0, 0, (const float*)nullptr); }
}

template <int LI> __device__ __forceinline__ bf16* resid() { return LI ? (bf16*)KOUT : (bf16*)(KWS + WS_HB); }
template <int FI, int SITE, bool WITH_PP> __device__ __forceinline__ void ffn_half(const Frame& F, cg::grid_group& grid) {
#ifdef PROBE_FFI
    { unsigned char* ws = KWS; pg8::EpiSwiglu E{(pg8::bf16_t*)(ws + WS_POOL), (const float*)(ws + WS_SS) + (size_t)SITE * T * 16};
      GEMM_PHASE(pg8::EpiSwiglu, resid<(FI >> 1)>(), (bf16*)(ws + WS_WFFI) + (size_t)FI * 2 * DFF * DM, 2 * DFF, DM, E); }
    SEAM();
#endif
    { unsigned char* ws = KWS; pg8::EpiSwiglu E{(pg8::bf16_t*)(ws + WS_POOL), (const float*)(ws + WS_SS) + (size_t)SITE * T * 16};
      GEMM_PHASE(pg8::EpiSwiglu, resid<(FI >> 1)>(), (bf16*)(ws + WS_WFFI) + (size_t)FI * 2 * DFF * DM, 2 * DFF, DM, E); }
    SEAM();
    { unsigned char* ws = KWS; bf16* R = resid<(FI >> 1)>(); pg8::EpiRes E{(const pg8::bf16_t*)R, (pg8::bf16_t*)R, (float*)(ws + WS_SS) + (size_t)(SITE + 1) * T * 16, 0.5f};
      GEMM_PHASE(pg8::EpiRes, ws + WS_POOL, (bf16*)(ws + WS_WFFO) + (size_t)FI * DM * DFF, DM, DFF, E); }
    if (WITH_PP) { unsigned char* ws = KWS; constexpr int LI = FI >> 1; pg8::EpiPlain E{(pg8::bf16_t*)(ws + WS_POOL + 176 * MiB), DM, (const float*)nullptr, 0, 0, 1.0f};
      GEMM_PHASE(pg8::EpiPlain, (bf16*)(ws + WS_PB) + (size_t)LI * T * DPLE, (bf16*)(ws + WS_WPP) + (size_t)LI * DM * DPLE, DM, DPLE, E); }
    SEAM();
}
template <int LI> __device__ __forceinline__ void ple_phase(const Frame& F, cg::grid_group& grid) {
    { unsigned char* ws = KWS; float* SS = (float*)(ws + WS_SS); bf16* R = resid<LI>();
      pg8::EpiPle<LI == 1> E{(const pg8::bf16_t*)R, (pg8::bf16_t*)KOUT, (float*)(ws + WS_POOL), SS + (size_t)(4 * LI + 4) * T * 16, SS + (size_t)(4 * LI + 3) * T * 16, (const pg8::bf16_t*)(ws + WS_POOL + 176 * MiB)};
      GEMM_PHASE(pg8::EpiPle<LI == 1>, R, (bf16*)(ws + WS_WPG) + (size_t)LI * DM * DM, DM, DM, E); }
    SEAM();
}
__device__ __forceinline__ void retention_mixer(const Frame& F, cg::grid_group& grid) {
    { unsigned char* ws = KWS; pg8::EpiRetIn E{(pg8::bf16_t*)(ws + WS_POOL), (pg8::bf16_t*)(ws + WS_POOL + 64 * MiB), (pg8::bf16_t*)(ws + WS_POOL + 128 * MiB), (const float*)(ws + WS_SS) + (size_t)T * 16, (const float*)(ws + WS_ROPE)};
      GEMM_PHASE(pg8::EpiRetIn, ws + WS_HB, ws + WS_WRIN, 4096, DM, E); }
    SEAM();
#ifdef PROBE_RET
    { unsigned char* ws = KWS; ret::ret_phase((LAS char*)F.lds, (const bf16*)(ws + WS_POOL), (const bf16*)(ws + WS_POOL + 64 * MiB), (bf16*)(ws + WS_POOL + 128 * MiB), (float*)(ws + WS_HSS), F.vcu, KARG(15) == 1ull); }
    SEAM();
#endif
    { unsigned char* ws = KWS; ret::ret_phase((LAS char*)F.lds, (const bf16*)(ws + WS_POOL), (const bf16*)(ws + WS_POOL + 64 * MiB), (bf16*)(ws + WS_POOL + 128 * MiB), (float*)(ws + WS_HSS), F.vcu); }
    SEAM();
    { unsigned char* ws = KWS; pg8::EpiRetGate E{(pg8::bf16_t*)(ws + WS_POOL + 128 * MiB), (const float*)(ws + WS_SS) + (size_t)T * 16, (const float*)(ws + WS_HSS), KIN(6)};
      GEMM_PHASE(pg8::EpiRetGate, ws + WS_HB, ws + WS_WRG, 2048, DM, E); }
    SEAM();
    { unsigned char* ws = KWS; pg8::EpiRes E{(const pg8::bf16_t*)(ws + WS_HB), (pg8::bf16_t*)(ws + WS_HB), (float*)(ws + WS_SS) + 2 * (size_t)T * 16, 1.0f};
      GEMM_PHASE(pg8::EpiRes, ws + WS_POOL + 128 * MiB, ws + WS_WRO, DM, 2048, E); }
    SEAM();
}
__device__ __forceinline__ void fox_mixer(const Frame& F, cg::grid_group& grid, unsigned char* lds_generic) {
    { unsigned char* ws = KWS; pg8::EpiPlain E{(pg8::bf16_t*)(ws + WS_POOL), DM, (const float*)(ws + WS_SS) + 5 * (size_t)T * 16, DM, (size_t)(64 * MiB / 2), attn_body::C2};
      GEMM_PHASE(pg8::EpiPlain, KOUT, ws + WS_WFIN, 3072, DM, E); }
    { unsigned char* ws = KWS; const bf16* HB = (const bf16*)KOUT; const bf16* WFZ = (const bf16*)(ws + WS_WFZ); float* LOGF = (float*)(ws + WS_LOGF); const float* ssm = (const float*)(ws + WS_SS) + 5 * (size_t)T * 16; const float* fox_b_f = KIN(9);
      const int gw = F.vcu * NWAVES + F.wave, NGW = F.G * NWAVES;
      for (int task = gw; task < T / 16; task += NGW) {
        const int m16 = F.lane & 15, g = F.lane >> 4; f32x4 a4 = (f32x4){0.f, 0.f, 0.f, 0.f};
        const bf16* ar = HB + (size_t)(16 * task + m16) * DM + 8 * g; const bf16* br = WFZ + (size_t)m16 * DM + 8 * g;
#pragma unroll 8
        for (int s = 0; s < 32; ++s) a4 = __builtin_amdgcn_mfma_f32_16x16x32_bf16(*(const bf16x8*)(ar + 32 * s), *(const bf16x8*)(br + 32 * s), a4, 0, 0, 0);
        const float bfh = fox_b_f[m16];
#pragma unroll
        for (int r = 0; r < 4; ++r) { const int t = 16 * task + 4 * g + r; const float z = a4[r] * pg8::rinv_of(ssm, t) + bfh;
            LOGF[(size_t)t * 16 + m16] = fminf(z, 0.f) - log1pf(__expf(-fabsf(z))); } } }
    SEAM();
    {
        unsigned char* ws = KWS; const float* LOGF = (const float*)(ws + WS_LOGF);
        const int bh = F.vcu >> 1, b = bh >> 4, h = bh & 15; LAS float* nb = (LAS float*)(F.lds + attn_body::LDS_NB); LAS float* wtot = (LAS float*)(F.lds + attn_body::LDS_WS);
        float v[8]; float run = 0.f;
#pragma unroll
        for (int q = 0; q < 8; ++q) { run += LOGF[((size_t)b * SEQ + 8 * F.tid + q) * 16 + h]; v[q] = run; }
        float incl = run;
#pragma unroll
        for (int o = 1; o < 64; o <<= 1) { const float y = __shfl_up(incl, o); if (F.lane >= o) incl += y; }
        if (F.lane == 63) wtot[F.wave] = incl;
        __syncthreads();
        float off = incl - run;
        for (int w2 = 0; w2 < F.wave; ++w2) off += wtot[w2];
#pragma unroll
        for (int q = 0; q < 8; ++q) nb[8 * F.tid + q] = -(off + v[q]) * 1.4426950408889634f;
        __syncthreads();
        const attn_body::bf16* FQ = (const attn_body::bf16*)(ws + WS_POOL);
        const attn_body::AttnTensors AT{FQ, FQ + (size_t)T * DM, FQ + (size_t)2 * T * DM, (attn_body::bf16*)FQ};
        const attn_body::StaticOrder S((int)F.G, (int)blockIdx.x);
#ifdef PROBE_ATTN
        attn_body::attn_phase<attn_body::StaticOrder>((char*)lds_generic, AT, S, KARG(15) == 1ull);
#endif
        attn_body::attn_phase<attn_body::StaticOrder, 64>((char*)lds_generic, AT, S);
    }
    SEAM();
    { unsigned char* ws = KWS; bf16* R = (bf16*)KOUT; pg8::EpiRes E{(const pg8::bf16_t*)R, (pg8::bf16_t*)R, (float*)(ws + WS_SS) + 6 * (size_t)T * 16, 1.0f};
      GEMM_PHASE(pg8::EpiRes, ws + WS_POOL, ws + WS_WFO, DM, DM, E); }
    SEAM();
}

__global__ void __launch_bounds__(NWAVES * 64, 2) hybrid_fwd(Args args) {
    extern __shared__ __attribute__((aligned(16))) unsigned char lds[];
    cg::grid_group grid = cg::this_grid();
    Frame F; F.lds = (LAS unsigned char*)lds; F.tid = threadIdx.x; F.lane = F.tid & 63; F.wave = __builtin_amdgcn_readfirstlane(F.tid >> 6);
    F.G = gridDim.x; { const int bx = blockIdx.x; F.vcu = (F.G % 8 == 0) ? (bx % 8) * (F.G / 8) + bx / 8 : bx; }
    if (F.tid < 64) ((LAS unsigned*)(F.lds + RING_BYTES))[F.tid] = 0u;
    __syncthreads();
    (void)xcd_barrier_post((unsigned*)(KWS + WS_BAR), (volatile LAS unsigned*)(F.lds + RING_BYTES) + 8);
    p0_prologue(F);
    grid.sync();
#ifdef PROBE_P0
    p0_prologue(F);
    SEAM();
#endif
    ffn_half<0, 0, false>(F, grid);
    retention_mixer(F, grid);
    ffn_half<1, 2, true>(F, grid);
    ple_phase<0>(F, grid);
    ffn_half<2, 4, false>(F, grid);
    fox_mixer(F, grid, lds);
    ffn_half<3, 6, true>(F, grid);
    ple_phase<1>(F, grid);
#ifdef PROBE_SYNC
#pragma unroll 1
    for (int i_ = 0; i_ < PROBE_SYNC; ++i_) grid.sync();
#endif
    { float* hres = KOUT; const float* hfin = (const float*)(KWS + WS_POOL); const float* final_norm_w = KIN(13); const int gw = F.vcu * NWAVES + F.wave, NGW = F.G * NWAVES;
      for (int m = gw; m < T; m += NGW) {
        const f32x4* xi = (const f32x4*)(hfin + (size_t)m * DM) + F.lane; f32x4* xr = (f32x4*)(hres + (size_t)m * DM) + F.lane; const f32x4* wr = (const f32x4*)final_norm_w + F.lane; f32x4 v[4]; float s = 0.f;
#pragma unroll
        for (int j = 0; j < 4; ++j) { v[j] = xi[64 * j]; s += (v[j].x * v[j].x + v[j].y * v[j].y) + (v[j].z * v[j].z + v[j].w * v[j].w); }
        const float ri = 1.0f / sqrtf(wave_sum(s) * (1.0f / DM) + 1e-6f);
#pragma unroll
        for (int j = 0; j < 4; ++j) xr[64 * j] = v[j] * ri * wr[64 * j];
      } }
}

extern "C" void kernel_launch(void* const* d_in, const int* in_sizes, int n_in, void* d_out, int out_size, void* d_ws, size_t ws_size, hipStream_t stream) {
    static int grid = 0;
    if (grid == 0) {
        if (n_in != 14 || out_size != T * DM || ws_size < WS_END) { fprintf(stderr, "kernel_launch: unexpected shapes (n_in %d out %d ws %zu)\n", n_in, out_size, ws_size); grid = -1; return; }
        int dev = 0, cus = 0, per_cu = 0;
        if (hipGetDevice(&dev) != hipSuccess || hipDeviceGetAttribute(&cus, hipDeviceAttributeMultiprocessorCount, dev) != hipSuccess) { grid = -1; return; }
        if (hipFuncSetAttribute((const void*)hybrid_fwd, hipFuncAttributeMaxDynamicSharedMemorySize, LDS_BYTES) != hipSuccess) { fprintf(stderr, "kernel_launch: hipFuncSetAttribute failed\n"); grid = -1; return; }
        if (hipOccupancyMaxActiveBlocksPerMultiprocessor(&per_cu, (const void*)hybrid_fwd, NWAVES * 64, LDS_BYTES) != hipSuccess || per_cu < 1) { fprintf(stderr, "kernel_launch: occupancy query says %d\n", per_cu); per_cu = 1; }
        (void)hipGetLastError();
        grid = cus * 1;
    }
    if (grid < 0) return;
    if (hipMemsetAsync((char*)d_ws + WS_BAR, 0, 16384, stream) != hipSuccess) { fprintf(stderr, "kernel_launch: memset failed\n"); return; }
    Args a{};
    for (int i = 0; i < 14; ++i) a.in[i] = (const float*)d_in[i];
    a.out = (float*)d_out; a.ws = (unsigned char*)d_ws;
    void* kargs[] = {&a};
    hipError_t e = hipLaunchCooperativeKernel((const void*)hybrid_fwd, dim3(grid), dim3(NWAVES * 64), kargs, LDS_BYTES, stream);
    if (e != hipSuccess) fprintf(stderr, "cooperative launch failed: %s (grid %d)\n", hipGetErrorString(e), grid);
}
```

Measured before the change: 4.172 ms.

## Shrink row sum-of-squares partials and batch epilogue loads in GEMM phases

Per-row sum-of-squares partials drop from 16 floats to 4 floats per row. Each GEMM tile now reduces its four column-wave partials through LDS before writing, and cross-lane reduction uses permlane swaps instead of shuffles. Epilogues load row norms, residuals, rope tables and gate inputs in batches ahead of the math to expose memory-level parallelism, and use fast rsq/exp/log intrinsics. Thread-index values are recomputed locally, likely to ease register pressure. The cost is an extra LDS barrier in each residual and PLE epilogue, plus more live registers from the prefetched values.

```diff
diff --git a/kernel.hip b/kernel.hip
--- a/kernel.hip
+++ b/kernel.hip
@@ -41,111 +41,184 @@
 __device__ __forceinline__ float sigm(float x) { return __builtin_amdgcn_rcpf(1.0f + __builtin_amdgcn_exp2f(-1.4426950408889634f * x)); }
 __device__ __forceinline__ f32x4 silu4(const f32x4 x) { return (f32x4){x[0] * sigm(x[0]), x[1] * sigm(x[1]), x[2] * sigm(x[2]), x[3] * sigm(x[3])}; }
 __device__ __forceinline__ f32x4 sigm4(const f32x4 x) { return (f32x4){sigm(x[0]), sigm(x[1]), sigm(x[2]), sigm(x[3])}; }
-__device__ __forceinline__ float sum16(const float* p) { const f32x4* q = (const f32x4*)p; const f32x4 a = q[0], b = q[1], c = q[2], d = q[3];
-    return (((a[0] + a[1]) + (a[2] + a[3])) + ((b[0] + b[1]) + (b[2] + b[3]))) + (((c[0] + c[1]) + (c[2] + c[3])) + ((d[0] + d[1]) + (d[2] + d[3]))); }
-__device__ __forceinline__ float rinv_of(const float* ss, int r) { return 1.0f / sqrtf(sum16(ss + (size_t)r * 16) * (1.0f / 1024.0f) + 1e-6f); }
+__device__ __forceinline__ float sum4v(const f32x4 a) { return (a[0] + a[1]) + (a[2] + a[3]); }
+__device__ __forceinline__ float sum16(const float* p) { const f32x4* q = (const f32x4*)p; const f32x4 a = q[0], b = q[1], c = q[2], d = q[3]; return (sum4v(a) + sum4v(b)) + (sum4v(c) + sum4v(d)); }
+__device__ __forceinline__ float rinv_of(const float* ss, int r) { return __builtin_amdgcn_rsqf(sum4v(*(const f32x4*)(ss + (size_t)r * 4)) * (1.0f / 1024.0f) + 1e-6f); }
 #define EPI_ARGS const f32x4 (&acc)[2][2][4][2], const Unit& u, int wr, int wc, int fr, int fq
 #define EPI_ROWS(ai, m) (u.pm * BM + (ai) * HALF + wr * 64 + (m) * 16 + fr)
+#define EPI_RINV8(ri, ss) float ri[2][4]; { f32x4 p_[2][4]; _Pragma("unroll") for (int ai = 0; ai < 2; ++ai) _Pragma("unroll") for (int m = 0; m < 4; ++m) p_[ai][m] = *(const f32x4*)((ss) + (size_t)EPI_ROWS(ai, m) * 4); \
+    _Pragma("unroll") for (int ai = 0; ai < 2; ++ai) _Pragma("unroll") for (int m = 0; m < 4; ++m) ri[ai][m] = __builtin_amdgcn_rsqf(sum4v(p_[ai][m]) * (1.0f / 1024.0f) + 1e-6f); }
+__device__ __forceinline__ void tile_sumsq(const float (&sqv)[2][4], const Unit& u, int wr, int wc, int fr, int fq, PG8_LAS float* xs, float* ssn) {
+#pragma unroll
+    for (int ai = 0; ai < 2; ++ai)
+#pragma unroll
+        for (int m = 0; m < 4; ++m) if (fq == 0) xs[(ai * HALF + wr * 64 + m * 16 + fr) * 4 + wc] = sqv[ai][m];
+    asm volatile("s_waitcnt lgkmcnt(0)" ::: "memory"); __builtin_amdgcn_s_barrier(); asm volatile("" ::: "memory");
+    const int tid = (wr * 4 + wc) * 64 + fq * 16 + fr;
+    if (tid < BM) { const f32x4 p = *(const PG8_LAS f32x4*)(xs + tid * 4); ssn[(size_t)(u.pm * BM + tid) * 4 + u.pn] = sum4v(p); }
+}
+__device__ __forceinline__ float xsum_fq(float x) { auto a = __builtin_amdgcn_permlane16_swap(__float_as_uint(x), __float_as_uint(x), false, false); x = __uint_as_float(a[0]) + __uint_as_float(a[1]);
+    auto b = __builtin_amdgcn_permlane32_swap(__float_as_uint(x), __float_as_uint(x), false, false); return __uint_as_float(b[0]) + __uint_as_float(b[1]); }
+#define SQ8(v0, v1) ((v0[0] * v0[0] + v0[1] * v0[1]) + (v0[2] * v0[2] + v0[3] * v0[3]) + (v1[0] * v1[0] + v1[1] * v1[1]) + (v1[2] * v1[2] + v1[3] * v1[3]))
 
 struct EpiSwiglu { static constexpr bool PERM = true, AFTER_DRAIN = false; bf16_t* act; const float* ss;
     __device__ __forceinline__ void operator()(EPI_ARGS) const {
         const int col0 = u.pn * HALF + wc * 32 + 8 * fq;
+        EPI_RINV8(ri, ss)
 #pragma unroll
         for (int ai = 0; ai < 2; ++ai)
 #pragma unroll
-            for (int m = 0; m < 4; ++m) { const int r = EPI_ROWS(ai, m); const float ri = rinv_of(ss, r);
-                const f32x4 a0 = silu4(acc[ai][0][m][0] * ri) * (acc[ai][1][m][0] * ri), a1 = silu4(acc[ai][0][m][1] * ri) * (acc[ai][1][m][1] * ri);
+            for (int m = 0; m < 4; ++m) { const int r = EPI_ROWS(ai, m); const float rv = ri[ai][m];
+                const f32x4 a0 = silu4(acc[ai][0][m][0] * rv) * (acc[ai][1][m][0] * rv), a1 = silu4(acc[ai][0][m][1] * rv) * (acc[ai][1][m][1] * rv);
                 *(u32x4*)(act + (size_t)r * 2816 + col0) = pack8(a0, a1); }
     }
 };
-struct EpiRes { static constexpr bool PERM = true, AFTER_DRAIN = false; const bf16_t* rin; bf16_t* rout; float* ssn; float scale;
+struct EpiRes { static constexpr bool PERM = true, AFTER_DRAIN = false; const bf16_t* rin; bf16_t* rout; float* ssn; float scale; PG8_LAS float* xs;
     __device__ __forceinline__ void operator()(EPI_ARGS) const {
+        float sqv[2][4];
 #pragma unroll
         for (int ai = 0; ai < 2; ++ai)
 #pragma unroll
-            for (int m = 0; m < 4; ++m) { const int r = EPI_ROWS(ai, m); float sq = 0.f;
-#pragma unroll
-                for (int bj = 0; bj < 2; ++bj) { const size_t off = (size_t)r * 1024 + u.pn * BM + bj * HALF + wc * 32 + 8 * fq;
-                    f32x4 h0, h1; unpack8(*(const u32x4*)(rin + off), h0, h1);
+          for (int mh = 0; mh < 4; mh += 2) { u32x4 hv[4][2];
+#pragma unroll
+            for (int m = mh; m < mh + 2; ++m)
+#pragma unroll
+                for (int bj = 0; bj < 2; ++bj) hv[m][bj] = *(const u32x4*)(rin + (size_t)EPI_ROWS(ai, m) * 1024 + u.pn * BM + bj * HALF + wc * 32 + 8 * fq);
+#pragma unroll
+            for (int m = mh; m < mh + 2; ++m) { float sq = 0.f;
+#pragma unroll
+                for (int bj = 0; bj < 2; ++bj) { const size_t off = (size_t)EPI_ROWS(ai, m) * 1024 + u.pn * BM + bj * HALF + wc * 32 + 8 * fq;
+                    f32x4 h0, h1; unpack8(hv[m][bj], h0, h1);
                     const f32x4 v0 = h0 + acc[ai][bj][m][0] * scale, v1 = h1 + acc[ai][bj][m][1] * scale;
-                    *(u32x4*)(rout + off) = pack8(v0, v1);
-                    sq += (v0[0] * v0[0] + v0[1] * v0[1]) + (v0[2] * v0[2] + v0[3] * v0[3]) + (v1[0] * v1[0] + v1[1] * v1[1]) + (v1[2] * v1[2] + v1[3] * v1[3]); }
-                sq += __shfl_xor(sq, 16); sq += __shfl_xor(sq, 32); if (fq == 0) ssn[(size_t)r * 16 + u.pn * 4 + wc] = sq; }
+                    *(u32x4*)(rout + off) = pack8(v0, v1); sq += SQ8(v0, v1); }
+                sq = xsum_fq(sq); sqv[ai][m] = sq; }
+            asm volatile("" ::: "memory"); }
+        tile_sumsq(sqv, u, wr, wc, fr, fq, xs, ssn);
     }
 };
-template <bool F32OUT> struct EpiPle { static constexpr bool PERM = true, AFTER_DRAIN = false; const bf16_t* rin; bf16_t* rout; float* fout; float* ssn; const float* ss; const bf16_t* pp;
+template <bool F32OUT> struct EpiPle { static constexpr bool PERM = true, AFTER_DRAIN = false; const bf16_t* rin; bf16_t* rout; float* fout; float* ssn; const float* ss; const bf16_t* pp; PG8_LAS float* xs;
     __device__ __forceinline__ void operator()(EPI_ARGS) const {
-#pragma unroll
-        for (int ai = 0; ai < 2; ++ai)
-#pragma unroll
-            for (int m = 0; m < 4; ++m) { const int r = EPI_ROWS(ai, m); const float ri = rinv_of(ss, r); float sq = 0.f;
-#pragma unroll
-                for (int bj = 0; bj < 2; ++bj) { const size_t off = (size_t)r * 1024 + u.pn * BM + bj * HALF + wc * 32 + 8 * fq;
-                    f32x4 p0, p1, h0, h1; unpack8(*(const u32x4*)(pp + off), p0, p1); unpack8(*(const u32x4*)(rin + off), h0, h1);
-                    const f32x4 v0 = h0 + sigm4(acc[ai][bj][m][0] * ri) * p0, v1 = h1 + sigm4(acc[ai][bj][m][1] * ri) * p1;
+        float sqv[2][4];
+#pragma unroll
+        for (int ai = 0; ai < 2; ++ai) { float ri4[4]; { f32x4 p_[4];
+#pragma unroll
+            for (int m = 0; m < 4; ++m) p_[m] = *(const f32x4*)(ss + (size_t)EPI_ROWS(ai, m) * 4);
+#pragma unroll
+            for (int m = 0; m < 4; ++m) ri4[m] = __builtin_amdgcn_rsqf(sum4v(p_[m]) * (1.0f / 1024.0f) + 1e-6f); }
+#pragma unroll
+          for (int mh = 0; mh < 4; mh += 2) { u32x4 hv[4][2], pv[4][2];
+#pragma unroll
+            for (int m = mh; m < mh + 2; ++m)
+#pragma unroll
+                for (int bj = 0; bj < 2; ++bj) { const size_t off = (size_t)EPI_ROWS(ai, m) * 1024 + u.pn * BM + bj * HALF + wc * 32 + 8 * fq; hv[m][bj] = *(const u32x4*)(rin + off); pv[m][bj] = *(const u32x4*)(pp + off); }
+#pragma unroll
+            for (int m = mh; m < mh + 2; ++m) { float sq = 0.f; const float rv = ri4[m];
+#pragma unroll
+                for (int bj = 0; bj < 2; ++bj) { const size_t off = (size_t)EPI_ROWS(ai, m) * 1024 + u.pn * BM + bj * HALF + wc * 32 + 8 * fq;
+                    f32x4 p0, p1, h0, h1; unpack8(pv[m][bj], p0, p1); unpack8(hv[m][bj], h0, h1);
+                    const f32x4 v0 = h0 + sigm4(acc[ai][bj][m][0] * rv) * p0, v1 = h1 + sigm4(acc[ai][bj][m][1] * rv) * p1;
                     if (F32OUT) { *(f32x4*)(fout + off) = v0; *(f32x4*)(fout + off + 4) = v1; }
-                    else { *(u32x4*)(rout + off) = pack8(v0, v1);
-                        sq += (v0[0] * v0[0] + v0[1] * v0[1]) + (v0[2] * v0[2] + v0[3] * v0[3]) + (v1[0] * v1[0] + v1[1] * v1[1]) + (v1[2] * v1[2] + v1[3] * v1[3]); } }
-                if (!F32OUT) { sq += __shfl_xor(sq, 16); sq += __shfl_xor(sq, 32); if (fq == 0) ssn[(size_t)r * 16 + u.pn * 4 + wc] = sq; } }
+                    else { *(u32x4*)(rout + off) = pack8(v0, v1); sq += SQ8(v0, v1); } }
+                sq = xsum_fq(sq); sqv[ai][m] = sq; }
+            asm volatile("" ::: "memory"); } }
+        if (!F32OUT) tile_sumsq(sqv, u, wr, wc, fr, fq, xs, ssn);
     }
 };
-struct EpiPlain { static constexpr bool PERM = true, AFTER_DRAIN = false; bf16_t* O; int ldc; const float* ss; int split_cols; size_t split_stride; float scale0;
+template <bool HAS_SS> struct EpiPlain { static constexpr bool PERM = true, AFTER_DRAIN = false; bf16_t* O; int ldc; const float* ss; int split_cols; size_t split_stride; float scale0;
     __device__ __forceinline__ void operator()(EPI_ARGS) const {
         int colt = u.pn * BM; bf16_t* base = O; float sc = 1.f;
         if (split_cols) { const int t = colt / split_cols; base += (size_t)t * split_stride; colt -= t * split_cols; if (t == 0) sc = scale0; }
         const int col0 = colt + wc * 32 + 8 * fq;
+        float ri[2][4];
+        if (HAS_SS) { EPI_RINV8(rq, ss)
+#pragma unroll
+            for (int ai = 0; ai < 2; ++ai)
+#pragma unroll
+                for (int m = 0; m < 4; ++m) ri[ai][m] = rq[ai][m] * sc; }
+        else {
+#pragma unroll
+            for (int ai = 0; ai < 2; ++ai)
+#pragma unroll
+                for (int m = 0; m < 4; ++m) ri[ai][m] = sc; }
 #pragma unroll
         for (int ai = 0; ai < 2; ++ai)
 #pragma unroll
-            for (int m = 0; m < 4; ++m) { const int r = EPI_ROWS(ai, m); const float ri = (ss ? rinv_of(ss, r) : 1.0f) * sc;
-#pragma unroll
-                for (int bj = 0; bj < 2; ++bj) *(u32x4*)(base + (size_t)r * ldc + col0 + bj * HALF) = pack8(acc[ai][bj][m][0] * ri, acc[ai][bj][m][1] * ri); }
+            for (int m = 0; m < 4; ++m) { const int r = EPI_ROWS(ai, m); const float rv = ri[ai][m];
+#pragma unroll
+                for (int bj = 0; bj < 2; ++bj) *(u32x4*)(base + (size_t)r * ldc + col0 + bj * HALF) = pack8(acc[ai][bj][m][0] * rv, acc[ai][bj][m][1] * rv); }
     }
 };
 struct EpiRetIn { static constexpr bool PERM = true, AFTER_DRAIN = false; bf16_t* Qt; bf16_t* Kt; bf16_t* V; const float* ss; const float* rope  ;
     __device__ __forceinline__ void operator()(EPI_ARGS) const {
         const int pn = u.pn;
+        EPI_RINV8(ri, ss)
         if (pn >= 8) {
             const int col0 = (pn - 8) * BM + wc * 32 + 8 * fq;
 #pragma unroll
             for (int ai = 0; ai < 2; ++ai)
 #pragma unroll
-                for (int m = 0; m < 4; ++m) { const int r = EPI_ROWS(ai, m); const float ri = rinv_of(ss, r);
-#pragma unroll
-                    for (int bj = 0; bj < 2; ++bj) *(u32x4*)(V + (size_t)r * 2048 + col0 + bj * HALF) = pack8(acc[ai][bj][m][0] * ri, acc[ai][bj][m][1] * ri); }
+                for (int m = 0; m < 4; ++m) { const int r = EPI_ROWS(ai, m); const float rv = ri[ai][m];
+#pragma unroll
+                    for (int bj = 0; bj < 2; ++bj) *(u32x4*)(V + (size_t)r * 2048 + col0 + bj * HALF) = pack8(acc[ai][bj][m][0] * rv, acc[ai][bj][m][1] * rv); }
             return;
         }
         const bool isk = pn >= 4; const int hd = pn & 3; bf16_t* outp = isk ? Kt : Qt;
-        const float lg = log2f(1.0f - exp2f(-5.0f - (float)hd));
+        const float lg = __builtin_amdgcn_logf(1.0f - __builtin_amdgcn_exp2f(-5.0f - (float)hd));
         const int j0 = wc * 32 + 8 * fq;
 #pragma unroll
         for (int ai = 0; ai < 2; ++ai)
 #pragma unroll
-            for (int m = 0; m < 4; ++m) { const int r = EPI_ROWS(ai, m); const int pos = r & 4095; const float e1 = (float)((pos & 63) + 1) * lg;
-                const float f = rinv_of(ss, r) * (isk ? 0.0625f * exp2f(-e1) : exp2f(e1));
-                const f32x4* cs = (const f32x4*)(rope + ((size_t)pos * 128 + j0) * 2);
-                const f32x4 c01 = cs[0], c23 = cs[1], c45 = cs[2], c67 = cs[3];
+          for (int mh = 0; mh < 4; mh += 2) { f32x4 cs[4][4];
+#pragma unroll
+            for (int m = mh; m < mh + 2; ++m) { const f32x4* cp = (const f32x4*)(rope + ((size_t)(EPI_ROWS(ai, m) & 4095) * 128 + j0) * 2);
+#pragma unroll
+                for (int q = 0; q < 4; ++q) cs[m][q] = cp[q]; }
+#pragma unroll
+            for (int m = mh; m < mh + 2; ++m) { const int r = EPI_ROWS(ai, m); const int pos = r & 4095; const float e1 = (float)((pos & 63) + 1) * lg;
+                const float f = ri[ai][m] * (isk ? 0.0625f * __builtin_amdgcn_exp2f(-e1) : __builtin_amdgcn_exp2f(e1));
+                const f32x4 c01 = cs[m][0], c23 = cs[m][1], c45 = cs[m][2], c67 = cs[m][3];
                 const f32x4 x10 = acc[ai][0][m][0] * f, x11 = acc[ai][0][m][1] * f, x20 = acc[ai][1][m][0] * f, x21 = acc[ai][1][m][1] * f;
                 const f32x4 cc0 = (f32x4){c01[0], c01[2], c23[0], c23[2]}, sn0 = (f32x4){c01[1], c01[3], c23[1], c23[3]};
                 const f32x4 cc1 = (f32x4){c45[0], c45[2], c67[0], c67[2]}, sn1 = (f32x4){c45[1], c45[3], c67[1], c67[3]};
                 const f32x4 y10 = x10 * cc0 - x20 * sn0, y11 = x11 * cc1 - x21 * sn1, y20 = x10 * sn0 + x20 * cc0, y21 = x11 * sn1 + x21 * cc1;
                 bf16_t* rowp = outp + (size_t)r * 1024 + hd * 256 + j0;
                 *(u32x4*)(rowp) = pack8(y10, y11); *(u32x4*)(rowp + HALF) = pack8(y20, y21); }
+            asm volatile("" ::: "memory"); }
     }
 };
 struct EpiRetGate { static constexpr bool PERM = true, AFTER_DRAIN = false; bf16_t* Y; const float* ss; const float* hss; const float* gnw;
     __device__ __forceinline__ void operator()(EPI_ARGS) const {
         const int hd = u.pn >> 1;
+        EPI_RINV8(ri, ss)
+        float hr[2][4];
 #pragma unroll
         for (int ai = 0; ai < 2; ++ai)
 #pragma unroll
-            for (int m = 0; m < 4; ++m) { const int r = EPI_ROWS(ai, m); const float ri = rinv_of(ss, r); const float hr = 1.0f / sqrtf(sum16(hss + ((size_t)r * 4 + hd) * 16) * (1.0f / 512.0f) + 1e-6f);
-#pragma unroll
-                for (int bj = 0; bj < 2; ++bj) { const int c = u.pn * BM + bj * HALF + wc * 32 + 8 * fq; bf16_t* p = Y + (size_t)r * 2048 + c;
-                    f32x4 o0, o1; unpack8(*(const u32x4*)p, o0, o1);
-                    const f32x4 g0 = *(const f32x4*)(gnw + c) * hr, g1 = *(const f32x4*)(gnw + c + 4) * hr;
-                    *(u32x4*)p = pack8(silu4(acc[ai][bj][m][0] * ri) * o0 * g0, silu4(acc[ai][bj][m][1] * ri) * o1 * g1); }
-            }
+          for (int mh = 0; mh < 4; mh += 2) { f32x4 hp[4][4];
+#pragma unroll
+            for (int m = mh; m < mh + 2; ++m)
+#pragma unroll
+                for (int q = 0; q < 4; ++q) hp[m][q] = *(const f32x4*)(hss + ((size_t)EPI_ROWS(ai, m) * 4 + hd) * 16 + 4 * q);
+#pragma unroll
+            for (int m = mh; m < mh + 2; ++m) hr[ai][m] = __builtin_amdgcn_rsqf(((sum4v(hp[m][0]) + sum4v(hp[m][1])) + (sum4v(hp[m][2]) + sum4v(hp[m][3]))) * (1.0f / 512.0f) + 1e-6f); }
+        f32x4 gw[2][2];
+#pragma unroll
+        for (int bj = 0; bj < 2; ++bj) { const int c = u.pn * BM + bj * HALF + wc * 32 + 8 * fq; gw[bj][0] = *(const f32x4*)(gnw + c); gw[bj][1] = *(const f32x4*)(gnw + c + 4); }
+#pragma unroll
+        for (int ai = 0; ai < 2; ++ai)
+#pragma unroll
+          for (int mh = 0; mh < 4; mh += 2) { u32x4 ov[4][2];
+#pragma unroll
+            for (int m = mh; m < mh + 2; ++m)
+#pragma unroll
+                for (int bj = 0; bj < 2; ++bj) ov[m][bj] = *(const u32x4*)(Y + (size_t)EPI_ROWS(ai, m) * 2048 + u.pn * BM + bj * HALF + wc * 32 + 8 * fq);
+#pragma unroll
+            for (int m = mh; m < mh + 2; ++m) { const float rv = ri[ai][m], hv = hr[ai][m];
+#pragma unroll
+                for (int bj = 0; bj < 2; ++bj) { bf16_t* p = Y + (size_t)EPI_ROWS(ai, m) * 2048 + u.pn * BM + bj * HALF + wc * 32 + 8 * fq;
+                    f32x4 o0, o1; unpack8(ov[m][bj], o0, o1);
+                    *(u32x4*)p = pack8(silu4(acc[ai][bj][m][0] * rv) * o0 * (gw[bj][0] * hv), silu4(acc[ai][bj][m][1] * rv) * o1 * (gw[bj][1] * hv)); } }
+            asm volatile("" ::: "memory"); }
     }
 };
 template <class Epi, class Sched, bool ALIGN_EPI = false, bool SP2 = false>
@@ -239,7 +312,8 @@
             }
         }
         if constexpr (ALIGN_EPI) { if (wr == 0) PG8_BAR; }
-        if constexpr (!Epi::AFTER_DRAIN) { E(acc, cur, wr, wc, fr, fq); S.done(cur); }
+        if constexpr (!Epi::AFTER_DRAIN) { int te_ = tid; asm volatile("" : "+v"(te_)); const int le_ = te_ & 63;
+            E(acc, cur, wr, wc, le_ & 15, le_ >> 4); S.done(cur); }
         if (!has_next) break;
 #pragma unroll
         for (int a = 0; a < 2; ++a)
@@ -692,7 +766,7 @@
         { float sq = 0.f;
 #pragma unroll
             for (int ee = 0; ee < 2; ++ee) { const f32x4 o = oa[ee]; sq += (o[0] * o[0] + o[1] * o[1]) + (o[2] * o[2] + o[3] * o[3]); opk[ee] = pk4(o); }
-            sq += __shfl_xor(sq, 16); sq += __shfl_xor(sq, 32); osq = sq; }
+            sq = pg8::xsum_fq(sq); osq = sq; }
 #pragma unroll
         for (int ks = 0; ks < 2; ++ks)
 #pragma unroll
@@ -715,12 +789,13 @@
 }
 
 struct Args { const float* in[14]; float* out; unsigned char* ws; };
-struct Frame { LAS unsigned char* lds; int tid, lane, wave, vcu, G; };
-
+struct Frame { LAS unsigned char* lds; int vcu, G; };
+#define TID_FRESH(tid, lane, wave) int tid##_ = threadIdx.x; asm volatile("" : "+v"(tid##_)); const int tid = tid##_, lane = tid & 63, wave = __builtin_amdgcn_readfirstlane(tid >> 6); (void)lane; (void)wave;
+
+#define swz_xor(v, pat) __int_as_float(__builtin_amdgcn_ds_swizzle(__float_as_int(v), (pat)))
 __device__ __forceinline__ float wave_sum(float v) {
-#pragma unroll
-    for (int o = 1; o < 64; o <<= 1) v += __shfl_xor(v, o);
-    return v;
+    v += swz_xor(v, (1 << 10) | 0x1f); v += swz_xor(v, (2 << 10) | 0x1f); v += swz_xor(v, (4 << 10) | 0x1f); v += swz_xor(v, (8 << 10) | 0x1f); v += swz_xor(v, (16 << 10) | 0x1f);
+    auto b = __builtin_amdgcn_permlane32_swap(__float_as_uint(v), __float_as_uint(v), false, false); return __uint_as_float(b[0]) + __uint_as_float(b[1]);
 }
 __device__ __forceinline__ void prep_item(const float* W, int K, int Nsrc, bf16* WT, int rows, int mode, int coloff, const float* ks, LAS float* scr, int item, int lane) {
     const int nblk = rows / 32, kb = item / nblk, nb = item % nblk, k0 = 64 * kb, n0 = 32 * nb;
@@ -742,7 +817,7 @@
     asm volatile("s_waitcnt lgkmcnt(0)" ::: "memory");
 }
 #define PREP(Wp, K_, Nsrc_, WTp, rows_, mode_, coloff_, ksp) do { const int nit_ = ((K_) / 64) * ((rows_) / 32); \
-    for (int it_ = gw; it_ < nit_; it_ += NGW) prep_item((Wp), (K_), (Nsrc_), (WTp), (rows_), (mode_), (coloff_), (ksp), scr, it_, F.lane); } while (0)
+    for (int it_ = gw; it_ < nit_; it_ += NGW) prep_item((Wp), (K_), (Nsrc_), (WTp), (rows_), (mode_), (coloff_), (ksp), scr, it_, flane); } while (0)
 
 typedef const volatile __attribute__((address_space(4))) unsigned long long* kargp_t;
 #define KARG(i) ((unsigned long long)(*((kargp_t)__builtin_amdgcn_kernarg_segment_ptr() + (i))))
@@ -750,15 +825,18 @@
 #define KOUT ((float*)(GAS float*)KARG(14))
 #define KWS ((unsigned char*)(GAS unsigned char*)KARG(15))
 #define SEAM() do { XcdBarrier b_; b_.bar = (unsigned*)(KWS + WS_BAR); b_.x = xb_xcc_id(); b_.st = (volatile LAS unsigned*)(F.lds + RING_BYTES) + 8; xcd_barrier(b_); } while (0)
-#define GEMM_PHASE(EpiT, Aop, Bop, N_, K_, Eobj) do { pg8::Gemm g_{(const pg8::bf16_t*)(Aop), (const pg8::bf16_t*)(Bop), T, (N_), (K_)}; pg8::StaticOrder S_; S_.init(T, (N_), F.G, (int)blockIdx.x); \
+#define XS ((LAS float*)(F.lds + RING_BYTES + 1024))
+#define GEMM_PHASE(EpiT, Aop, Bop, N_, K_, Eobj) do { int k_ = (K_); asm volatile("" : "+s"(k_));     \
+        pg8::Gemm g_{(const pg8::bf16_t*)(Aop), (const pg8::bf16_t*)(Bop), T, (N_), k_}; pg8::StaticOrder S_; S_.init(T, (N_), F.G, (int)blockIdx.x); \
         pg8::gemm_phase<EpiT, pg8::StaticOrder, true, true>(F.lds, g_, S_, (Eobj)); } while (0)
 
 __device__ __forceinline__ void p0_prologue(const Frame& F) {
+    TID_FRESH(ftid, flane, fwave)
     unsigned char* ws = KWS;
     const float* norm_w = KIN(2);
     float* SS = (float*)(ws + WS_SS); float* HSS = (float*)(ws + WS_HSS);
-    const int gw = F.vcu * NWAVES + F.wave, NGW = F.G * NWAVES, gtid = gw * 64 + F.lane, NGT = NGW * 64;
-    LAS float* scr = (LAS float*)(F.lds + F.wave * 16384);
+    const int gw = F.vcu * NWAVES + fwave, NGW = F.G * NWAVES, gtid = gw * 64 + flane, NGT = NGW * 64;
+    LAS float* scr = (LAS float*)(F.lds + fwave * 16384);
     { float* ROPE = (float*)(ws + WS_ROPE);
       for (int i = gtid; i < 4096 * 128; i += NGT) { const int pos = i >> 7, j = i & 127;
         const float inv = exp2f(-(float)j * (13.287712379549449f / 128.0f)); const float ang = (float)pos * inv;
@@ -770,12 +848,12 @@
 #pragma unroll
         for (int rr = 0; rr < 2; ++rr)
 #pragma unroll
-            for (int j = 0; j < 4; ++j) v[rr][j] = __builtin_nontemporal_load((const f32x4*)(x + (size_t)(m + rr * (T / 2)) * DM) + F.lane + 64 * j);
-#pragma unroll
-        for (int rr = 0; rr < 2; ++rr) { float s = 0.f; unsigned long long* o8 = (unsigned long long*)(HB + (size_t)(m + rr * (T / 2)) * DM) + F.lane;
+            for (int j = 0; j < 4; ++j) v[rr][j] = __builtin_nontemporal_load((const f32x4*)(x + (size_t)(m + rr * (T / 2)) * DM) + flane + 64 * j);
+#pragma unroll
+        for (int rr = 0; rr < 2; ++rr) { float s = 0.f; unsigned long long* o8 = (unsigned long long*)(HB + (size_t)(m + rr * (T / 2)) * DM) + flane;
 #pragma unroll
             for (int j = 0; j < 4; ++j) { const f32x4 q = v[rr][j]; s += (q.x * q.x + q.y * q.y) + (q.z * q.z + q.w * q.w); o8[64 * j] = (unsigned long long)pk2(q.x, q.y) | ((unsigned long long)pk2(q.z, q.w) << 32); }
-            s = wave_sum(s); if (F.lane < 16) SS[(size_t)(m + rr * (T / 2)) * 16 + F.lane] = F.lane == 0 ? s : 0.f; } } }
+            s = wave_sum(s); if (flane < 4) SS[(size_t)(m + rr * (T / 2)) * 4 + flane] = flane == 0 ? s : 0.f; } } }
     { const float* pin = KIN(1); bf16* PB = (bf16*)(ws + WS_PB);
       for (int i = gtid; i < 2 * T * DPLE / 16; i += NGT) { f32x4 v[4];
 #pragma unroll
@@ -802,27 +880,27 @@
 template <int LI> __device__ __forceinline__ bf16* resid() { return LI ? (bf16*)KOUT : (bf16*)(KWS + WS_HB); }
 template <int FI, int SITE, bool WITH_PP> __device__ __forceinline__ void ffn_half(const Frame& F, cg::grid_group& grid) {
 #ifdef PROBE_FFI
-    { unsigned char* ws = KWS; pg8::EpiSwiglu E{(pg8::bf16_t*)(ws + WS_POOL), (const float*)(ws + WS_SS) + (size_t)SITE * T * 16};
+    { unsigned char* ws = KWS; pg8::EpiSwiglu E{(pg8::bf16_t*)(ws + WS_POOL), (const float*)(ws + WS_SS) + (size_t)SITE * T * 4};
       GEMM_PHASE(pg8::EpiSwiglu, resid<(FI >> 1)>(), (bf16*)(ws + WS_WFFI) + (size_t)FI * 2 * DFF * DM, 2 * DFF, DM, E); }
     SEAM();
 #endif
-    { unsigned char* ws = KWS; pg8::EpiSwiglu E{(pg8::bf16_t*)(ws + WS_POOL), (const float*)(ws + WS_SS) + (size_t)SITE * T * 16};
+    { unsigned char* ws = KWS; pg8::EpiSwiglu E{(pg8::bf16_t*)(ws + WS_POOL), (const float*)(ws + WS_SS) + (size_t)SITE * T * 4};
       GEMM_PHASE(pg8::EpiSwiglu, resid<(FI >> 1)>(), (bf16*)(ws + WS_WFFI) + (size_t)FI * 2 * DFF * DM, 2 * DFF, DM, E); }
     SEAM();
-    { unsigned char* ws = KWS; bf16* R = resid<(FI >> 1)>(); pg8::EpiRes E{(const pg8::bf16_t*)R, (pg8::bf16_t*)R, (float*)(ws + WS_SS) + (size_t)(SITE + 1) * T * 16, 0.5f};
+    { unsigned char* ws = KWS; bf16* R = resid<(FI >> 1)>(); pg8::EpiRes E{(const pg8::bf16_t*)R, (pg8::bf16_t*)R, (float*)(ws + WS_SS) + (size_t)(SITE + 1) * T * 4, 0.5f, XS};
       GEMM_PHASE(pg8::EpiRes, ws + WS_POOL, (bf16*)(ws + WS_WFFO) + (size_t)FI * DM * DFF, DM, DFF, E); }
-    if (WITH_PP) { unsigned char* ws = KWS; constexpr int LI = FI >> 1; pg8::EpiPlain E{(pg8::bf16_t*)(ws + WS_POOL + 176 * MiB), DM, (const float*)nullptr, 0, 0, 1.0f};
-      GEMM_PHASE(pg8::EpiPlain, (bf16*)(ws + WS_PB) + (size_t)LI * T * DPLE, (bf16*)(ws + WS_WPP) + (size_t)LI * DM * DPLE, DM, DPLE, E); }
+    if (WITH_PP) { unsigned char* ws = KWS; constexpr int LI = FI >> 1; pg8::EpiPlain<false> E{(pg8::bf16_t*)(ws + WS_POOL + 176 * MiB), DM, (const float*)nullptr, 0, 0, 1.0f};
+      GEMM_PHASE(pg8::EpiPlain<false>, (bf16*)(ws + WS_PB) + (size_t)LI * T * DPLE, (bf16*)(ws + WS_WPP) + (size_t)LI * DM * DPLE, DM, DPLE, E); }
     SEAM();
 }
 template <int LI> __device__ __forceinline__ void ple_phase(const Frame& F, cg::grid_group& grid) {
     { unsigned char* ws = KWS; float* SS = (float*)(ws + WS_SS); bf16* R = resid<LI>();
-      pg8::EpiPle<LI == 1> E{(const pg8::bf16_t*)R, (pg8::bf16_t*)KOUT, (float*)(ws + WS_POOL), SS + (size_t)(4 * LI + 4) * T * 16, SS + (size_t)(4 * LI + 3) * T * 16, (const pg8::bf16_t*)(ws + WS_POOL + 176 * MiB)};
+      pg8::EpiPle<LI == 1> E{(const pg8::bf16_t*)R, (pg8::bf16_t*)KOUT, (float*)(ws + WS_POOL), SS + (size_t)(4 * LI + 4) * T * 4, SS + (size_t)(4 * LI + 3) * T * 4, (const pg8::bf16_t*)(ws + WS_POOL + 176 * MiB), XS};
       GEMM_PHASE(pg8::EpiPle<LI == 1>, R, (bf16*)(ws + WS_WPG) + (size_t)LI * DM * DM, DM, DM, E); }
     SEAM();
 }
 __device__ __forceinline__ void retention_mixer(const Frame& F, cg::grid_group& grid) {
-    { unsigned char* ws = KWS; pg8::EpiRetIn E{(pg8::bf16_t*)(ws + WS_POOL), (pg8::bf16_t*)(ws + WS_POOL + 64 * MiB), (pg8::bf16_t*)(ws + WS_POOL + 128 * MiB), (const float*)(ws + WS_SS) + (size_t)T * 16, (const float*)(ws + WS_ROPE)};
+    { unsigned char* ws = KWS; pg8::EpiRetIn E{(pg8::bf16_t*)(ws + WS_POOL), (pg8::bf16_t*)(ws + WS_POOL + 64 * MiB), (pg8::bf16_t*)(ws + WS_POOL + 128 * MiB), (const float*)(ws + WS_SS) + (size_t)T * 4, (const float*)(ws + WS_ROPE)};
       GEMM_PHASE(pg8::EpiRetIn, ws + WS_HB, ws + WS_WRIN, 4096, DM, E); }
     SEAM();
 #ifdef PROBE_RET
@@ -831,20 +909,21 @@
 #endif
     { unsigned char* ws = KWS; ret::ret_phase((LAS char*)F.lds, (const bf16*)(ws + WS_POOL), (const bf16*)(ws + WS_POOL + 64 * MiB), (bf16*)(ws + WS_POOL + 128 * MiB), (float*)(ws + WS_HSS), F.vcu); }
     SEAM();
-    { unsigned char* ws = KWS; pg8::EpiRetGate E{(pg8::bf16_t*)(ws + WS_POOL + 128 * MiB), (const float*)(ws + WS_SS) + (size_t)T * 16, (const float*)(ws + WS_HSS), KIN(6)};
+    { unsigned char* ws = KWS; pg8::EpiRetGate E{(pg8::bf16_t*)(ws + WS_POOL + 128 * MiB), (const float*)(ws + WS_SS) + (size_t)T * 4, (const float*)(ws + WS_HSS), KIN(6)};
       GEMM_PHASE(pg8::EpiRetGate, ws + WS_HB, ws + WS_WRG, 2048, DM, E); }
     SEAM();
-    { unsigned char* ws = KWS; pg8::EpiRes E{(const pg8::bf16_t*)(ws + WS_HB), (pg8::bf16_t*)(ws + WS_HB), (float*)(ws + WS_SS) + 2 * (size_t)T * 16, 1.0f};
+    { unsigned char* ws = KWS; pg8::EpiRes E{(const pg8::bf16_t*)(ws + WS_HB), (pg8::bf16_t*)(ws + WS_HB), (float*)(ws + WS_SS) + 2 * (size_t)T * 4, 1.0f, XS};
       GEMM_PHASE(pg8::EpiRes, ws + WS_POOL + 128 * MiB, ws + WS_WRO, DM, 2048, E); }
     SEAM();
 }
 __device__ __forceinline__ void fox_mixer(const Frame& F, cg::grid_group& grid, unsigned char* lds_generic) {
-    { unsigned char* ws = KWS; pg8::EpiPlain E{(pg8::bf16_t*)(ws + WS_POOL), DM, (const float*)(ws + WS_SS) + 5 * (size_t)T * 16, DM, (size_t)(64 * MiB / 2), attn_body::C2};
-      GEMM_PHASE(pg8::EpiPlain, KOUT, ws + WS_WFIN, 3072, DM, E); }
-    { unsigned char* ws = KWS; const bf16* HB = (const bf16*)KOUT; const bf16* WFZ = (const bf16*)(ws + WS_WFZ); float* LOGF = (float*)(ws + WS_LOGF); const float* ssm = (const float*)(ws + WS_SS) + 5 * (size_t)T * 16; const float* fox_b_f = KIN(9);
-      const int gw = F.vcu * NWAVES + F.wave, NGW = F.G * NWAVES;
+    { unsigned char* ws = KWS; pg8::EpiPlain<true> E{(pg8::bf16_t*)(ws + WS_POOL), DM, (const float*)(ws + WS_SS) + 5 * (size_t)T * 4, DM, (size_t)(64 * MiB / 2), attn_body::C2};
+      GEMM_PHASE(pg8::EpiPlain<true>, KOUT, ws + WS_WFIN, 3072, DM, E); }
+    { unsigned char* ws = KWS; const bf16* HB = (const bf16*)KOUT; const bf16* WFZ = (const bf16*)(ws + WS_WFZ); float* LOGF = (float*)(ws + WS_LOGF); const float* ssm = (const float*)(ws + WS_SS) + 5 * (size_t)T * 4; const float* fox_b_f = KIN(9);
+      TID_FRESH(ztid, zlane, zwave)
+      const int gw = F.vcu * NWAVES + zwave, NGW = F.G * NWAVES;
       for (int task = gw; task < T / 16; task += NGW) {
-        const int m16 = F.lane & 15, g = F.lane >> 4; f32x4 a4 = (f32x4){0.f, 0.f, 0.f, 0.f};
+        const int m16 = zlane & 15, g = zlane >> 4; f32x4 a4 = (f32x4){0.f, 0.f, 0.f, 0.f};
         const bf16* ar = HB + (size_t)(16 * task + m16) * DM + 8 * g; const bf16* br = WFZ + (size_t)m16 * DM + 8 * g;
 #pragma unroll 8
         for (int s = 0; s < 32; ++s) a4 = __builtin_amdgcn_mfma_f32_16x16x32_bf16(*(const bf16x8*)(ar + 32 * s), *(const bf16x8*)(br + 32 * s), a4, 0, 0, 0);
@@ -854,20 +933,21 @@
             LOGF[(size_t)t * 16 + m16] = fminf(z, 0.f) - log1pf(__expf(-fabsf(z))); } } }
     SEAM();
     {
+        TID_FRESH(stid, slane, swave)
         unsigned char* ws = KWS; const float* LOGF = (const float*)(ws + WS_LOGF);
         const int bh = F.vcu >> 1, b = bh >> 4, h = bh & 15; LAS float* nb = (LAS float*)(F.lds + attn_body::LDS_NB); LAS float* wtot = (LAS float*)(F.lds + attn_body::LDS_WS);
         float v[8]; float run = 0.f;
 #pragma unroll
-        for (int q = 0; q < 8; ++q) { run += LOGF[((size_t)b * SEQ + 8 * F.tid + q) * 16 + h]; v[q] = run; }
+        for (int q = 0; q < 8; ++q) { run += LOGF[((size_t)b * SEQ + 8 * stid + q) * 16 + h]; v[q] = run; }
         float incl = run;
 #pragma unroll
-        for (int o = 1; o < 64; o <<= 1) { const float y = __shfl_up(incl, o); if (F.lane >= o) incl += y; }
-        if (F.lane == 63) wtot[F.wave] = incl;
+        for (int o = 1; o < 64; o <<= 1) { const float y = __int_as_float(__builtin_amdgcn_ds_bpermute((slane - o) << 2, __float_as_int(incl))); if (slane >= o) incl += y; }
+        if (slane == 63) wtot[swave] = incl;
         __syncthreads();
         float off = incl - run;
-        for (int w2 = 0; w2 < F.wave; ++w2) off += wtot[w2];
-#pragma unroll
-        for (int q = 0; q < 8; ++q) nb[8 * F.tid + q] = -(off + v[q]) * 1.4426950408889634f;
+        for (int w2 = 0; w2 < swave; ++w2) off += wtot[w2];
+#pragma unroll
+        for (int q = 0; q < 8; ++q) nb[8 * stid + q] = -(off + v[q]) * 1.4426950408889634f;
         __syncthreads();
         const attn_body::bf16* FQ = (const attn_body::bf16*)(ws + WS_POOL);
         const attn_body::AttnTensors AT{FQ, FQ + (size_t)T * DM, FQ + (size_t)2 * T * DM, (attn_body::bf16*)FQ};
@@ -878,7 +958,7 @@
         attn_body::attn_phase<attn_body::StaticOrder, 64>((char*)lds_generic, AT, S);
     }
     SEAM();
-    { unsigned char* ws = KWS; bf16* R = (bf16*)KOUT; pg8::EpiRes E{(const pg8::bf16_t*)R, (pg8::bf16_t*)R, (float*)(ws + WS_SS) + 6 * (size_t)T * 16, 1.0f};
+    { unsigned char* ws = KWS; bf16* R = (bf16*)KOUT; pg8::EpiRes E{(const pg8::bf16_t*)R, (pg8::bf16_t*)R, (float*)(ws + WS_SS) + 6 * (size_t)T * 4, 1.0f, XS};
       GEMM_PHASE(pg8::EpiRes, ws + WS_POOL, ws + WS_WFO, DM, DM, E); }
     SEAM();
 }
@@ -886,9 +966,9 @@
 __global__ void __launch_bounds__(NWAVES * 64, 2) hybrid_fwd(Args args) {
     extern __shared__ __attribute__((aligned(16))) unsigned char lds[];
     cg::grid_group grid = cg::this_grid();
-    Frame F; F.lds = (LAS unsigned char*)lds; F.tid = threadIdx.x; F.lane = F.tid & 63; F.wave = __builtin_amdgcn_readfirstlane(F.tid >> 6);
+    Frame F; F.lds = (LAS unsigned char*)lds;
     F.G = gridDim.x; { const int bx = blockIdx.x; F.vcu = (F.G % 8 == 0) ? (bx % 8) * (F.G / 8) + bx / 8 : bx; }
-    if (F.tid < 64) ((LAS unsigned*)(F.lds + RING_BYTES))[F.tid] = 0u;
+    if (threadIdx.x < 64) ((LAS unsigned*)(F.lds + RING_BYTES))[threadIdx.x] = 0u;
     __syncthreads();
     (void)xcd_barrier_post((unsigned*)(KWS + WS_BAR), (volatile LAS unsigned*)(F.lds + RING_BYTES) + 8);
     p0_prologue(F);
@@ -909,9 +989,9 @@
 #pragma unroll 1
     for (int i_ = 0; i_ < PROBE_SYNC; ++i_) grid.sync();
 #endif
-    { float* hres = KOUT; const float* hfin = (const float*)(KWS + WS_POOL); const float* final_norm_w = KIN(13); const int gw = F.vcu * NWAVES + F.wave, NGW = F.G * NWAVES;
+    { float* hres = KOUT; const float* hfin = (const float*)(KWS + WS_POOL); const float* final_norm_w = KIN(13); TID_FRESH(ntid, nlane, nwave) const int gw = F.vcu * NWAVES + nwave, NGW = F.G * NWAVES;
       for (int m = gw; m < T; m += NGW) {
-        const f32x4* xi = (const f32x4*)(hfin + (size_t)m * DM) + F.lane; f32x4* xr = (f32x4*)(hres + (size_t)m * DM) + F.lane; const f32x4* wr = (const f32x4*)final_norm_w + F.lane; f32x4 v[4]; float s = 0.f;
+        const f32x4* xi = (const f32x4*)(hfin + (size_t)m * DM) + nlane; f32x4* xr = (f32x4*)(hres + (size_t)m * DM) + nlane; const f32x4* wr = (const f32x4*)final_norm_w + nlane; f32x4 v[4]; float s = 0.f;
 #pragma unroll
         for (int j = 0; j < 4; ++j) { v[j] = xi[64 * j]; s += (v[j].x * v[j].x + v[j].y * v[j].y) + (v[j].z * v[j].z + v[j].w * v[j].w); }
         const float ri = 1.0f / sqrtf(wave_sum(s) * (1.0f / DM) + 1e-6f);
```

After: 4.094 ms. Within noise of the previous version (-1.9%).
